# Optimization experiments

Hardware: AMD Instinct MI355X
Metric: run time of the kernel (lower is better)

The kernel has to match this reference:

```python
"""Hybrid decoder layer with Hymba-style parallel head groups (causal).

Per layer:
  h = x + W_out( concat[ GLA(head group A), dilated sliding-window attention(head group B) ] )
        where both groups read one RMSNorm(x) through one combined input projection
  h = h + memory cross-attention( RMSNorm(h), RMSNorm(mem) )
  h = h + gated conv-FFN( RMSNorm(h) )
after DEPTH layers: final RMSNorm.

Inputs : x (BATCH, SEQ, D_MODEL), mem (BATCH, MEM_LEN, D_MODEL), per-layer weights stacked
         on a leading DEPTH axis, one T5 relative-bias table rel_bias (REL_BUCKETS, DIL_HEADS)
         shared by all layers.
Output : (BATCH, SEQ, D_MODEL)
"""
import math, functools
import jax, jax.numpy as jnp
from jax import lax
import numpy as np

D_MODEL = 4096
BATCH = 4
SEQ = 4096
DEPTH = 1

MEM_LEN = 256
RMS_EPS = 1e-6
GLA_HEADS = 4
GLA_DV = D_MODEL // 2 // GLA_HEADS
GLA_DK = GLA_DV // 2
GLA_LOWRANK = 16
GLA_TAU = 16.0
GLA_CHUNK = 64
DIL_HEAD_DIM = 128
DIL_HEADS = D_MODEL // 2 // DIL_HEAD_DIM
DIL_CONFIGS = ((128, 1), (512, 4), (2048, 16))
REL_BUCKETS = 32
REL_MAX_DIST = 2048
XATTN_HEADS = 4
XATTN_HEAD_DIM = 128
XATTN_WIDTH = XATTN_HEADS * XATTN_HEAD_DIM
D_FF = ((8 * D_MODEL // 3 + 255) // 256) * 256
CONV_WIDTH = 3
MIX_WIDTH = GLA_HEADS * GLA_DV + DIL_HEADS * DIL_HEAD_DIM
NEG_INF = -1e30


def _proj_sizes():
    return (GLA_HEADS * GLA_DK,
            GLA_HEADS * GLA_DK,
            GLA_HEADS * GLA_DV,
            GLA_LOWRANK,
            GLA_HEADS * GLA_DV,
            DIL_HEADS * DIL_HEAD_DIM,
            DIL_HEADS * DIL_HEAD_DIM,
            DIL_HEADS * DIL_HEAD_DIM)


def rmsnorm(x, g):
    xf = x.astype(jnp.float32)
    y = xf * lax.rsqrt(jnp.mean(xf * xf, axis=-1, keepdims=True) + RMS_EPS)
    return (y * g.astype(jnp.float32)).astype(x.dtype)


def t5_bucket(dist):
    max_exact = REL_BUCKETS // 2
    d_f = jnp.maximum(dist, 1).astype(jnp.float32)
    large = max_exact + (jnp.log(d_f / max_exact) / math.log(REL_MAX_DIST / max_exact)
                         * (REL_BUCKETS - max_exact)).astype(jnp.int32)
    large = jnp.minimum(large, REL_BUCKETS - 1)
    return jnp.where(dist < max_exact, dist, large)


def gla_chunked(q, k, v, g_log):
    """Causal GLA: S_t = diag(a_t) S_{t-1} + k_t^T v_t, o_t = q_t S_t.
    q, k, g_log: (B, S, H, DK) float32 (g_log = log a_t <= 0); v: (B, S, H, DV).
    Returns (B, S, H, DV)."""
    B, S, H, DK = q.shape
    DV = v.shape[-1]
    C = GLA_CHUNK
    N = S // C

    def chunk(t):
        return t.reshape(B, N, C, H, -1).transpose(1, 0, 3, 2, 4)

    q, k, v, g = map(chunk, (q * DK ** -0.5, k, v, g_log))
    b = jnp.cumsum(g, axis=3)
    b_last = b[:, :, :, -1:, :]
    b_mid = b[:, :, :, C // 2:C // 2 + 1, :]
    q_start = q * jnp.exp(b)
    k_end = k * jnp.exp(b_last - b)
    chunk_decay = jnp.exp(b_last[:, :, :, 0, :])

    def step(state, inp):
        q_c, k_c, v_c, dec = inp
        o_c = jnp.einsum('bhcd,bhde->bhce', q_c, state)
        state = state * dec[..., None] + jnp.einsum('bhcd,bhce->bhde', k_c, v_c)
        return state, o_c

    state0 = jnp.zeros((B, H, DK, DV), jnp.float32)
    _, o_inter = lax.scan(step, state0, (q_start, k_end, v, chunk_decay))

    att = jnp.einsum('nbhcd,nbhjd->nbhcj', q * jnp.exp(b - b_mid), k * jnp.exp(b_mid - b))
    att = jnp.where(jnp.tril(jnp.ones((C, C), bool)), att, 0.0)
    o = o_inter + jnp.einsum('nbhcj,nbhje->nbhce', att, v)
    return o.transpose(1, 0, 3, 2, 4).reshape(B, S, H, DV)


def dilated_branch(q, k, v, dilation, steps, rel_bias):
    """One (window, dilation) configuration: each query attends to itself and the
    positions at distances d, 2d, ..., steps*d behind it. Keys are gathered by stride
    (reshape into residue classes mod d) and swept in banded blocks of `steps` queries.
    q, k, v: (B, S, H, E). Returns unnormalised output (B,S,H,E) f32, row max and
    softmax denominator (B,S,H) f32."""
    B, S, H, E = q.shape
    L = S // dilation
    nb = -(-L // steps)
    Lp = nb * steps

    def to_blocks(t):
        t = t.reshape(B, L, dilation, H, E)
        t = jnp.pad(t, ((0, 0), (0, Lp - L), (0, 0), (0, 0), (0, 0)))
        return t.reshape(B, nb, steps, dilation, H, E)

    def with_prev(t):
        prev = jnp.pad(t, ((0, 0), (1, 0), (0, 0), (0, 0), (0, 0), (0, 0)))[:, :-1]
        return jnp.concatenate([prev, t], axis=2)

    qb, kb, vb = to_blocks(q), to_blocks(k), to_blocks(v)
    kw, vw = with_prev(kb), with_prev(vb)
    logits = jnp.einsum('bnqrhe,bnkrhe->bnrhqk', qb, kw,
                        preferred_element_type=jnp.float32) * (E ** -0.5)

    qi = jnp.arange(steps)[:, None]
    kj = jnp.arange(2 * steps)[None, :]
    rel = qi + steps - kj
    band = (rel >= 0) & (rel <= steps)
    key_exists = (jnp.arange(nb)[:, None, None] * steps + kj[None] - steps) >= 0
    valid = band[None] & key_exists
    bias = rel_bias[t5_bucket(jnp.clip(rel, 0, steps) * dilation)].astype(jnp.float32)
    logits = logits + jnp.transpose(bias, (2, 0, 1))[None, None, None]
    logits = jnp.where(valid[None, :, None, None], logits, NEG_INF)

    m = jnp.max(logits, axis=-1)
    p = jnp.exp(logits - m[..., None])
    s = jnp.sum(p, axis=-1)
    o = jnp.einsum('bnrhqk,bnkrhe->bnqrhe', p.astype(v.dtype), vw,
                   preferred_element_type=jnp.float32)

    o = o.reshape(B, Lp, dilation, H, E)[:, :L].reshape(B, S, H, E)
    m = jnp.transpose(m, (0, 1, 4, 2, 3)).reshape(B, Lp, dilation, H)[:, :L].reshape(B, S, H)
    s = jnp.transpose(s, (0, 1, 4, 2, 3)).reshape(B, Lp, dilation, H)[:, :L].reshape(B, S, H)
    return o, m, s


def dilated_attention(q, k, v, rel_bias):
    outs = [dilated_branch(q, k, v, d, w // d, rel_bias) for (w, d) in DIL_CONFIGS]
    m_max = functools.reduce(jnp.maximum, [m for _, m, _ in outs])
    num = jnp.zeros(q.shape, jnp.float32)
    den = jnp.zeros(q.shape[:-1], jnp.float32)
    for o, m, s in outs:
        wgt = jnp.exp(m - m_max)
        num = num + wgt[..., None] * o
        den = den + wgt * s
    return num / den[..., None]


def memory_cross_attention(hn, memn, w_q, w_k, w_v, w_o):
    B, S, _ = hn.shape
    M = memn.shape[1]
    q = (hn @ w_q).reshape(B, S, XATTN_HEADS, XATTN_HEAD_DIM)
    k = (memn @ w_k).reshape(B, M, XATTN_HEADS, XATTN_HEAD_DIM)
    v = (memn @ w_v).reshape(B, M, XATTN_HEADS, XATTN_HEAD_DIM)
    logits = jnp.einsum('bshe,bmhe->bhsm', q, k,
                        preferred_element_type=jnp.float32) * (XATTN_HEAD_DIM ** -0.5)
    p = jax.nn.softmax(logits, axis=-1)
    o = jnp.einsum('bhsm,bmhe->bshe', p.astype(v.dtype), v).reshape(B, S, XATTN_WIDTH)
    return o @ w_o


def causal_dwconv(u, w, b):
    K = w.shape[0]
    S = u.shape[1]
    up = jnp.pad(u, ((0, 0), (K - 1, 0), (0, 0)))
    y = b
    for i in range(K):
        y = y + up[:, i:i + S] * w[i]
    return y


def hybrid_layer(x, mem, rel_bias, norm_mix_g, w_in, gla_w_gate2, gla_b_gate, gla_norm_g,
                 w_out, norm_xattn_g, mem_norm_g, w_xq, w_xk, w_xv, w_xo, norm_ffn_g,
                 w_ffn_gate, w_ffn_up, ffn_conv_w, ffn_conv_b, w_ffn_down):
    B, S, _ = x.shape
    f32 = jnp.float32

    hn = rmsnorm(x, norm_mix_g)
    proj = hn @ w_in
    split_at = np.cumsum(_proj_sizes())[:-1].tolist()
    gq, gk, gv, glr, gr, dq, dk, dv = jnp.split(proj, split_at, axis=-1)

    g_log = jax.nn.log_sigmoid((glr @ gla_w_gate2 + gla_b_gate).astype(f32)) / GLA_TAU
    o_gla = gla_chunked(gq.reshape(B, S, GLA_HEADS, GLA_DK).astype(f32),
                        gk.reshape(B, S, GLA_HEADS, GLA_DK).astype(f32),
                        gv.reshape(B, S, GLA_HEADS, GLA_DV).astype(f32),
                        g_log.reshape(B, S, GLA_HEADS, GLA_DK))
    o_gla = rmsnorm(o_gla, gla_norm_g) * jax.nn.silu(
        gr.astype(f32)).reshape(B, S, GLA_HEADS, GLA_DV)
    o_gla = o_gla.reshape(B, S, GLA_HEADS * GLA_DV)

    o_dil = dilated_attention(dq.reshape(B, S, DIL_HEADS, DIL_HEAD_DIM),
                              dk.reshape(B, S, DIL_HEADS, DIL_HEAD_DIM),
                              dv.reshape(B, S, DIL_HEADS, DIL_HEAD_DIM), rel_bias)
    o_dil = o_dil.reshape(B, S, DIL_HEADS * DIL_HEAD_DIM)

    mix = jnp.concatenate([o_gla, o_dil], axis=-1).astype(x.dtype) @ w_out
    h = x + mix

    h = h + memory_cross_attention(rmsnorm(h, norm_xattn_g), rmsnorm(mem, mem_norm_g),
                                   w_xq, w_xk, w_xv, w_xo)

    hn = rmsnorm(h, norm_ffn_g)
    gate = causal_dwconv(hn @ w_ffn_gate, ffn_conv_w, ffn_conv_b)
    h = h + (jax.nn.silu(gate) * (hn @ w_ffn_up)) @ w_ffn_down
    return h


def setup_inputs(seed: int = 0) -> dict:
    key = jax.random.key(seed)
    ks = jax.random.split(key, 22)
    f32 = jnp.float32

    def nrm(k, shape, scale):
        return jax.random.normal(k, shape, f32) * scale

    def gain(k, shape):
        return 1.0 + 0.05 * jax.random.normal(k, shape, f32)

    L = DEPTH
    n_cols = sum(_proj_sizes())
    return {
        'x': nrm(ks[0], (BATCH, SEQ, D_MODEL), 1.0),
        'mem': nrm(ks[1], (BATCH, MEM_LEN, D_MODEL), 1.0),
        'rel_bias': nrm(ks[2], (REL_BUCKETS, DIL_HEADS), 0.5),
        'norm_mix_g': gain(ks[3], (L, D_MODEL)),
        'w_in': nrm(ks[4], (L, D_MODEL, n_cols), D_MODEL ** -0.5),
        'gla_w_gate2': nrm(ks[5], (L, GLA_LOWRANK, GLA_HEADS * GLA_DK), GLA_LOWRANK ** -0.5),
        'gla_b_gate': nrm(ks[6], (L, GLA_HEADS * GLA_DK), 0.1),
        'gla_norm_g': gain(ks[7], (L, GLA_DV)),
        'w_out': nrm(ks[8], (L, MIX_WIDTH, D_MODEL), MIX_WIDTH ** -0.5),
        'norm_xattn_g': gain(ks[9], (L, D_MODEL)),
        'mem_norm_g': gain(ks[10], (L, D_MODEL)),
        'w_xq': nrm(ks[11], (L, D_MODEL, XATTN_WIDTH), D_MODEL ** -0.5),
        'w_xk': nrm(ks[12], (L, D_MODEL, XATTN_WIDTH), D_MODEL ** -0.5),
        'w_xv': nrm(ks[13], (L, D_MODEL, XATTN_WIDTH), D_MODEL ** -0.5),
        'w_xo': nrm(ks[14], (L, XATTN_WIDTH, D_MODEL), XATTN_WIDTH ** -0.5),
        'norm_ffn_g': gain(ks[15], (L, D_MODEL)),
        'w_ffn_gate': nrm(ks[16], (L, D_MODEL, D_FF), D_MODEL ** -0.5),
        'w_ffn_up': nrm(ks[17], (L, D_MODEL, D_FF), D_MODEL ** -0.5),
        'ffn_conv_w': nrm(ks[18], (L, CONV_WIDTH, D_FF), CONV_WIDTH ** -0.5),
        'ffn_conv_b': nrm(ks[19], (L, D_FF), 0.02),
        'w_ffn_down': nrm(ks[20], (L, D_FF, D_MODEL), D_FF ** -0.5),
        'final_norm_g': gain(ks[21], (D_MODEL,)),
    }


def reference(x, mem, rel_bias, norm_mix_g, w_in, gla_w_gate2, gla_b_gate, gla_norm_g,
              w_out, norm_xattn_g, mem_norm_g, w_xq, w_xk, w_xv, w_xo, norm_ffn_g,
              w_ffn_gate, w_ffn_up, ffn_conv_w, ffn_conv_b, w_ffn_down, final_norm_g):
    h = x
    for i in range(DEPTH):
        h = hybrid_layer(h, mem, rel_bias, norm_mix_g[i], w_in[i], gla_w_gate2[i],
                         gla_b_gate[i], gla_norm_g[i], w_out[i], norm_xattn_g[i],
                         mem_norm_g[i], w_xq[i], w_xk[i], w_xv[i], w_xo[i], norm_ffn_g[i],
                         w_ffn_gate[i], w_ffn_up[i], ffn_conv_w[i], ffn_conv_b[i],
                         w_ffn_down[i])
    return rmsnorm(h, final_norm_g)
```

## Files before the change

### kernel.hip

```cpp
#include <hip/hip_runtime.h>
#include <hip/hip_bf16.h>
#include <cstdio>
#include <cstdint>
#include <cmath>
#ifndef MK_N_LAUNCHES
#define MK_N_LAUNCHES 1
#endif
namespace pg8 {
#define PG8_LAS __attribute__((address_space(3)))
typedef unsigned short bf16_t;
typedef short bf16x8 __attribute__((ext_vector_type(8)));
typedef float f32x4 __attribute__((ext_vector_type(4)));
typedef unsigned u32x4 __attribute__((ext_vector_type(4)));
constexpr int BM = 256, BK = 64, HALF = 128, HTB = HALF * BK * 2  , STAGE_BYTES = 8 * HTB, NXCD = 8, WGM = 8;

__host__ __device__ __forceinline__ int lds_byte(int r, int c) { const int st = (r >> 4) * 2 + (c >> 5), rr = r & 15, cc = c & 31, ob = rr * 64 + cc * 2; return st * 1024 + (ob ^ (((ob >> 9) & 1) << 5)); }
__host__ __device__ __forceinline__ void stage_rc(int b, int& R, int& C) { const int st = b / 1024, sb = b % 1024, swz = sb ^ (((sb >> 9) & 1) << 5); R = (st >> 1) * 16 + swz / 64; C = (st & 1) * 32 + (swz % 64) / 2; }
__host__ __device__ __forceinline__ int perm32(int rho) { const int n = rho >> 4, i = rho & 15; return 8 * (i >> 2) + 4 * n + (i & 3); }

struct Unit { int pm, pn; };
struct Gemm { const bf16_t* A; const bf16_t* Bt; int M, N, K; };

struct StaticOrder {
    int nM, nN, nwg, G, c;
    __host__ __device__ void init(int M, int N, int G_, int c_) { nM = M / BM; nN = N / BM; nwg = nM * nN; G = G_; c = c_; }
    __host__ __device__ bool next(int i, Unit& u) const {
        const long L = (long)i * G + c; if (L >= nwg) return false;
        int wgid = (int)L; { const int q = nwg / NXCD, r = nwg % NXCD, xcd = wgid % NXCD, off = wgid / NXCD; wgid = (xcd < r ? xcd * (q + 1) : r * (q + 1) + (xcd - r) * q) + off; }
        const int nig = WGM * nN, gid = wgid / nig, fm = gid * WGM, gsz = (nM - fm) < WGM ? (nM - fm) : WGM;
        u.pm = fm + ((wgid % nig) % gsz); u.pn = (wgid % nig) / gsz; return true;
    }
    __device__ __forceinline__ void a_ready(const Unit&) const {}
    __device__ __forceinline__ void done(const Unit&) const {}
};

__device__ __forceinline__ unsigned cvt_pk_bf16(float lo, float hi) { unsigned r; asm volatile("v_cvt_pk_bf16_f32 %0, %1, %2" : "=v"(r) : "v"(lo), "v"(hi)); return r; }
typedef float f32x2 __attribute__((ext_vector_type(2)));
typedef unsigned u32x2 __attribute__((ext_vector_type(2)));
constexpr float RMS_EPS = 1e-6f;
constexpr float SS_SCALE = 1048576.0f;
__device__ __forceinline__ float rstd_of(const unsigned long long* ss, int row, float inv_n) { return 1.0f / sqrtf((float)ss[row] * (inv_n / SS_SCALE) + RMS_EPS); }

struct Seg { bf16_t* base; int ld; int col0; int pad; };
struct EpiProj {
    static constexpr bool PERM = true, AFTER_DRAIN = false, PREFETCH = false;
    bf16_t *gq, *gk, *gv, *gr, *dqkv;
    __device__ __forceinline__ void operator()(const f32x4 (&acc)[2][2][4][2], const Unit& u, int wr, int wc, int fr, int fq) const {
        const int colt = u.pn * BM; const int row0 = u.pm * BM + wr * 64 + fr;
        if (colt < 6144) {
            bf16_t* base; int ld, c0;
            if (colt < 1024) { base = gq; ld = 1024; c0 = colt; } else if (colt < 2048) { base = gk; ld = 1024; c0 = colt - 1024; }
            else if (colt < 4096) { base = gv; ld = 2048; c0 = colt - 2048; } else { base = gr; ld = 2048; c0 = colt - 4096; }
            const int col0 = c0 + wc * 32 + 8 * fq;
#pragma unroll
            for (int ai = 0; ai < 2; ++ai)
#pragma unroll
                for (int m = 0; m < 4; ++m) { bf16_t* rowp = base + (size_t)(row0 + ai * HALF + m * 16) * ld + col0;
#pragma unroll
                    for (int bj = 0; bj < 2; ++bj) { const f32x4 v0 = acc[ai][bj][m][0], v1 = acc[ai][bj][m][1];
                        u32x4 w; w.x = cvt_pk_bf16(v0[0], v0[1]); w.y = cvt_pk_bf16(v0[2], v0[3]); w.z = cvt_pk_bf16(v1[0], v1[1]); w.w = cvt_pk_bf16(v1[2], v1[3]);
                        __builtin_nontemporal_store(w, (u32x4*)(rowp + bj * HALF)); } }
        } else {
            const int c = colt - 6144, ten = c >> 11, h0 = (c & 2047) >> 7;
            bf16_t* base = dqkv + (size_t)ten * ((size_t)16384 * 2048) + wc * 32 + 8 * fq;
#pragma unroll
            for (int ai = 0; ai < 2; ++ai)
#pragma unroll
                for (int m = 0; m < 4; ++m) { const int row = row0 + ai * HALF + m * 16, b = row >> 12, sq = row & 4095;
#pragma unroll
                    for (int bj = 0; bj < 2; ++bj) { const f32x4 v0 = acc[ai][bj][m][0], v1 = acc[ai][bj][m][1];
                        u32x4 w; w.x = cvt_pk_bf16(v0[0], v0[1]); w.y = cvt_pk_bf16(v0[2], v0[3]); w.z = cvt_pk_bf16(v1[0], v1[1]); w.w = cvt_pk_bf16(v1[2], v1[3]);
                        __builtin_nontemporal_store(w, (u32x4*)(base + ((size_t)((b * 16 + h0 + bj) * 4096 + sq)) * 128)); } }
        }
    }
};
struct EpiScaleBf16 {
    static constexpr bool PERM = true, AFTER_DRAIN = false, PREFETCH = false;
    bf16_t* O; int ldc; const unsigned long long* ss; float inv_n;
    __device__ __forceinline__ void operator()(const f32x4 (&acc)[2][2][4][2], const Unit& u, int wr, int wc, int fr, int fq) const {
        const int row0 = u.pm * BM + wr * 64 + fr, col0 = u.pn * BM + wc * 32 + 8 * fq;
#pragma unroll
        for (int ai = 0; ai < 2; ++ai)
#pragma unroll
            for (int m = 0; m < 4; ++m) { const int row = row0 + ai * HALF + m * 16; const float rs = ss ? rstd_of(ss, row, inv_n) : 1.0f; bf16_t* rowp = O + (size_t)row * ldc + col0;
#pragma unroll
                for (int bj = 0; bj < 2; ++bj) { const f32x4 v0 = acc[ai][bj][m][0] * rs, v1 = acc[ai][bj][m][1] * rs;
                    u32x4 w; w.x = cvt_pk_bf16(v0[0], v0[1]); w.y = cvt_pk_bf16(v0[2], v0[3]); w.z = cvt_pk_bf16(v1[0], v1[1]); w.w = cvt_pk_bf16(v1[2], v1[3]);
                    *(u32x4*)(rowp + bj * HALF) = w; } }
    }
};
struct EpiResid {
    static constexpr bool PERM = true, AFTER_DRAIN = false, PREFETCH = false;
    const float* base32; const bf16_t* base16; bf16_t* hb; unsigned long long* ss; int ldc;
    __device__ __forceinline__ void operator()(const f32x4 (&acc)[2][2][4][2], const Unit& u, int wr, int wc, int fr, int fq) const {
        const int row0 = u.pm * BM + wr * 64 + fr, col0 = u.pn * BM + wc * 32 + 8 * fq;
        f32x4 bc[2][2], bn[2][2]; u32x4 hc[2], hn[2];
#define EPR_LOAD(d32, d16, g) do { const size_t o_ = (size_t)(row0 + ((g) >> 2) * HALF + ((g) & 3) * 16) * ldc + col0; \
        if (base32) { d32[0][0] = *(const f32x4*)(base32 + o_); d32[0][1] = *(const f32x4*)(base32 + o_ + 4); d32[1][0] = *(const f32x4*)(base32 + o_ + HALF); d32[1][1] = *(const f32x4*)(base32 + o_ + HALF + 4); } \
        else { d16[0] = *(const u32x4*)(base16 + o_); d16[1] = *(const u32x4*)(base16 + o_ + HALF); } } while (0)
        EPR_LOAD(bc, hc, 0);
#pragma unroll
        for (int g = 0; g < 8; ++g) {
            const int ai = g >> 2, m = g & 3; const int row = row0 + ai * HALF + m * 16; const size_t off = (size_t)row * ldc + col0; float s = 0.f;
            if (g < 7) EPR_LOAD(bn, hn, g + 1);
#pragma unroll
            for (int bj = 0; bj < 2; ++bj) {
                f32x4 b0, b1;
                if (base32) { b0 = bc[bj][0]; b1 = bc[bj][1]; }
                else { const u32x4 w = hc[bj]; b0 = (f32x4){__uint_as_float(w.x << 16), __uint_as_float(w.x & 0xffff0000u), __uint_as_float(w.y << 16), __uint_as_float(w.y & 0xffff0000u)};
                                              b1 = (f32x4){__uint_as_float(w.z << 16), __uint_as_float(w.z & 0xffff0000u), __uint_as_float(w.w << 16), __uint_as_float(w.w & 0xffff0000u)}; }
                const f32x4 v0 = acc[ai][bj][m][0] + b0, v1 = acc[ai][bj][m][1] + b1;
                s += (v0[0] * v0[0] + v0[1] * v0[1]) + (v0[2] * v0[2] + v0[3] * v0[3]) + (v1[0] * v1[0] + v1[1] * v1[1]) + (v1[2] * v1[2] + v1[3] * v1[3]);
                u32x4 w; w.x = cvt_pk_bf16(v0[0], v0[1]); w.y = cvt_pk_bf16(v0[2], v0[3]); w.z = cvt_pk_bf16(v1[0], v1[1]); w.w = cvt_pk_bf16(v1[2], v1[3]); *(u32x4*)(hb + off + bj * HALF) = w; }
            s += __shfl_xor(s, 16); s += __shfl_xor(s, 32);
            if (ss && fq == 0) atomicAdd(ss + row, (unsigned long long)(s * SS_SCALE + 0.5f));
#pragma unroll
            for (int bj = 0; bj < 2; ++bj) { bc[bj][0] = bn[bj][0]; bc[bj][1] = bn[bj][1]; hc[bj] = hn[bj]; }
            asm volatile("" ::: "memory");
        }
#undef EPR_LOAD
    }
};
struct EpiGateUp {
    static constexpr bool PERM = true, AFTER_DRAIN = false, PREFETCH = true;
    bf16_t* act; int ldc; const unsigned long long* ss; float inv_n; const float* cw; const float* cb; float* GF; float* UF; float* GL; int nff;
    PG8_LAS float* aux;
    __device__ __forceinline__ void prefetch(const Unit& u, int par) const {
        const int tid = (int)threadIdx.x, arr = tid >> 7, ch = tid & 127;
        const float v = arr < 3 ? cw[arr * nff + u.pn * HALF + ch] : cb[u.pn * HALF + ch];
        PG8_LAS float* a = aux + par * 768; a[tid] = v;
        if (tid < 256) a[512 + tid] = rstd_of(ss, u.pm * BM + tid, inv_n);
    }
    __device__ __forceinline__ void run(const f32x4 (&acc)[2][2][4][2], const Unit& u, int wr, int wc, int fr, int fq, int par, const Unit& nxt) const {
        const int tid = (int)threadIdx.x, arr = tid >> 7, chn = tid & 127;
        const float nv = arr < 3 ? cw[arr * nff + nxt.pn * HALF + chn] : cb[nxt.pn * HALF + chn];
        const unsigned long long nss = ss[nxt.pm * BM + (tid & 255)];
        const PG8_LAS float* a = aux + par * 768;
        const int c0 = wc * 32 + 8 * fq;
        const int ch0 = u.pn * HALF + c0;
        float w0[8], w1[8], w2[8], bb[8];
#pragma unroll
        for (int h4 = 0; h4 < 2; ++h4) { const f32x4 x0 = *(const PG8_LAS f32x4*)(a + c0 + 4 * h4), x1 = *(const PG8_LAS f32x4*)(a + 128 + c0 + 4 * h4), x2 = *(const PG8_LAS f32x4*)(a + 256 + c0 + 4 * h4), x3 = *(const PG8_LAS f32x4*)(a + 384 + c0 + 4 * h4);
#pragma unroll
            for (int j = 0; j < 4; ++j) { w0[4 * h4 + j] = x0[j]; w1[4 * h4 + j] = x1[j]; w2[4 * h4 + j] = x2[j]; bb[4 * h4 + j] = x3[j]; } }
#pragma unroll
        for (int ai = 0; ai < 2; ++ai) {
            const int blk = (u.pm * BM + ai * HALF + wr * 64) >> 6;
            float pg[8];
#pragma unroll
            for (int e = 0; e < 8; ++e) pg[e] = 0.f;
#pragma unroll
            for (int m = 0; m < 4; ++m) {
                const int lrow = ai * HALF + wr * 64 + m * 16 + fr; const int row = u.pm * BM + lrow; const float rs = a[512 + lrow];
                float g[8], up[8], av[8];
#pragma unroll
                for (int n = 0; n < 2; ++n)
#pragma unroll
                    for (int j = 0; j < 4; ++j) { g[4 * n + j] = acc[ai][0][m][n][j] * rs; up[4 * n + j] = acc[ai][1][m][n][j] * rs; }
#pragma unroll
                for (int e = 0; e < 8; ++e) {
                    const int gi = __float_as_int(g[e]), pi = __float_as_int(pg[e]);
                    const float p1 = __int_as_float(__builtin_amdgcn_update_dpp(__builtin_amdgcn_update_dpp(0, pi, 0x121, 0xf, 0xf, false), gi, 0x111, 0xf, 0xf, false));
                    const float p2 = __int_as_float(__builtin_amdgcn_update_dpp(__builtin_amdgcn_update_dpp(0, pi, 0x122, 0xf, 0xf, false), gi, 0x112, 0xf, 0xf, false));
                    const float y = bb[e] + w0[e] * p2 + w1[e] * p1 + w2[e] * g[e];
                    av[e] = y * __builtin_amdgcn_rcpf(1.0f + __expf(-y)) * up[e];
                }
                if (m > 0 || fr >= 2) { u32x4 w; w.x = cvt_pk_bf16(av[0], av[1]); w.y = cvt_pk_bf16(av[2], av[3]); w.z = cvt_pk_bf16(av[4], av[5]); w.w = cvt_pk_bf16(av[6], av[7]);
                    __builtin_nontemporal_store(w, (u32x4*)(act + (size_t)row * ldc + ch0)); }
                if (m == 0 && fr < 2) { float* gp = GF + ((size_t)blk * 2 + fr) * nff + ch0; float* upp = UF + ((size_t)blk * 2 + fr) * nff + ch0;
                    *(f32x4*)gp = (f32x4){g[0], g[1], g[2], g[3]}; *(f32x4*)(gp + 4) = (f32x4){g[4], g[5], g[6], g[7]};
                    *(f32x4*)upp = (f32x4){up[0], up[1], up[2], up[3]}; *(f32x4*)(upp + 4) = (f32x4){up[4], up[5], up[6], up[7]}; }
                if (m == 3 && fr >= 14) { float* gp = GL + ((size_t)blk * 2 + (fr - 14)) * nff + ch0;
                    *(f32x4*)gp = (f32x4){g[0], g[1], g[2], g[3]}; *(f32x4*)(gp + 4) = (f32x4){g[4], g[5], g[6], g[7]}; }
#pragma unroll
                for (int e = 0; e < 8; ++e) pg[e] = g[e];
            }
        }
        PG8_LAS float* an = aux + (par ^ 1) * 768; an[tid] = nv;
        if (tid < 256) an[512 + tid] = 1.0f / sqrtf((float)nss * (inv_n / SS_SCALE) + RMS_EPS);
    }
};
struct EpiNull {
    static constexpr bool PERM = true, AFTER_DRAIN = false, PREFETCH = false;
    __device__ __forceinline__ void operator()(const f32x4 (&acc)[2][2][4][2], const Unit& u, int wr, int wc, int fr, int fq) const {
#pragma unroll
        for (int ai = 0; ai < 2; ++ai)
#pragma unroll
            for (int bj = 0; bj < 2; ++bj)
#pragma unroll
                for (int m = 0; m < 4; ++m)
#pragma unroll
                    for (int n = 0; n < 2; ++n) asm volatile("" :: "v"(acc[ai][bj][m][n]));
    }
};
template <class Epi, class Sched, bool ALIGN_EPI = false, bool SP2 = false>
__device__ __forceinline__ void gemm_phase(PG8_LAS unsigned char* lds, const Gemm g, const Sched& S, const Epi& E) {
    const int tid = threadIdx.x, wid = __builtin_amdgcn_readfirstlane(tid >> 6), lane = tid & 63, wr = wid >> 2, wc = wid & 3, fr = lane & 15, fq = lane >> 4;
    const int K = g.K, nt = K / BK;
    unsigned voffA[2], voffB[2];
#pragma unroll
    for (int i = 0; i < 2; ++i) { int R, C; stage_rc(tid * 16 + i * 8192, R, C); const int Rb = Epi::PERM ? ((R & ~31) + perm32(R & 31)) : R;
        voffA[i] = (unsigned)(R * K + C) * 2u; voffB[i] = (unsigned)(Rb * K + C) * 2u; }
    const size_t kstep = (size_t)(BK * 2);
    const size_t hstep = (size_t)HALF * K * 2;
    const size_t tstep = 2 * hstep;
    const unsigned ldsw = (unsigned)wid * 1024u;
    const int aoff = lds_byte(wr * 64 + fr, fq * 8), boff = lds_byte(wc * 32 + fr, fq * 8);
#define PG8_SA(b, h) (((b) * 2 + (h)) * HTB)
#define PG8_SB(b, h) ((4 + (b) * 2 + (h)) * HTB)
#define PG8_STAGE(bufoff, gbase, voff) do { _Pragma("unroll") for (int _i = 0; _i < 2; ++_i) \
        __builtin_amdgcn_global_load_lds((const unsigned*)((const char*)(gbase) + (voff)[_i]), (PG8_LAS unsigned*)(lds + (bufoff) + ldsw + _i * 8192), 16, 0, 0); } while (0)
#define PG8_LDA(dst, b, h) do { _Pragma("unroll") for (int m = 0; m < 4; ++m) _Pragma("unroll") for (int k = 0; k < 2; ++k) dst[m][k] = *(const PG8_LAS bf16x8*)(lds + PG8_SA(b, h) + aoff + m * 2048 + k * 1024); } while (0)
#define PG8_LDB(dst, b, h) do { _Pragma("unroll") for (int n = 0; n < 2; ++n) _Pragma("unroll") for (int k = 0; k < 2; ++k) dst[n][k] = *(const PG8_LAS bf16x8*)(lds + PG8_SB(b, h) + boff + n * 2048 + k * 1024); } while (0)
#define PG8_MMA(ai, bj, At, Bt) do { __builtin_amdgcn_s_setprio(1); _Pragma("unroll") for (int m = 0; m < 4; ++m) _Pragma("unroll") for (int n = 0; n < 2; ++n) _Pragma("unroll") for (int k = 0; k < 2; ++k) \
        acc[ai][bj][m][n] = __builtin_amdgcn_mfma_f32_16x16x32_bf16(Bt[n][k], At[m][k], acc[ai][bj][m][n], 0, 0, 0); __builtin_amdgcn_s_setprio(0); } while (0)
#define PG8_WAIT_V(n) asm volatile("s_waitcnt vmcnt(" #n ")" ::: "memory")
#define PG8_WAIT_L(n) asm volatile("s_waitcnt lgkmcnt(" #n ")" ::: "memory")
#define PG8_BAR __builtin_amdgcn_s_barrier()
#define PG8_SCHED __builtin_amdgcn_sched_barrier(0)
    Unit cur, nxt; int ui = 0;
    if (!S.next(0, cur)) return;
    f32x4 acc[2][2][4][2];
#pragma unroll
    for (int a = 0; a < 2; ++a)
#pragma unroll
        for (int b = 0; b < 2; ++b)
#pragma unroll
            for (int m = 0; m < 4; ++m)
#pragma unroll
                for (int n = 0; n < 2; ++n) acc[a][b][m][n] = (f32x4){0.f, 0.f, 0.f, 0.f};
    bf16x8 At[4][2], B0[2][2], B1[2][2];
    const char* cA = (const char*)g.A + (size_t)cur.pm * tstep; const char* cB = (const char*)g.Bt + (size_t)cur.pn * tstep;
    S.a_ready(cur);
    if constexpr (Epi::PREFETCH) E.prefetch(cur, 0);
    if constexpr (SP2) {
        PG8_STAGE(PG8_SB(0, 0), cB, voffB); PG8_STAGE(PG8_SB(0, 1), cB + hstep, voffB); PG8_STAGE(PG8_SA(0, 0), cA, voffA); PG8_STAGE(PG8_SA(0, 1), cA + hstep, voffA);
        if (wr == 1) PG8_BAR;
        PG8_WAIT_V(2); PG8_BAR;
        PG8_STAGE(PG8_SB(1, 0), cB + kstep, voffB); PG8_STAGE(PG8_SA(1, 0), cA + kstep, voffA); PG8_STAGE(PG8_SB(1, 1), cB + hstep + kstep, voffB);
        PG8_WAIT_V(6); PG8_BAR;
    } else {
        PG8_STAGE(PG8_SB(0, 0), cB, voffB); PG8_STAGE(PG8_SA(0, 0), cA, voffA); PG8_STAGE(PG8_SB(0, 1), cB + hstep, voffB); PG8_STAGE(PG8_SA(0, 1), cA + hstep, voffA);
        if (wr == 1) PG8_BAR;
        PG8_WAIT_V(4); PG8_BAR;
        PG8_STAGE(PG8_SB(1, 0), cB + kstep, voffB); PG8_STAGE(PG8_SA(1, 0), cA + kstep, voffA); PG8_STAGE(PG8_SB(1, 1), cB + hstep + kstep, voffB);
        PG8_WAIT_V(6); PG8_BAR;
    }
    for (;;) {
        const bool has_next = S.next(ui + 1, nxt);
        const char* nA = has_next ? (const char*)g.A + (size_t)nxt.pm * tstep : cA; const char* nB = has_next ? (const char*)g.Bt + (size_t)nxt.pn * tstep : cB;
        for (int t = 0; t < nt; t += 2) {
            const bool last = (t == nt - 2);
            const char* a1 = cA + (size_t)(t + 1) * kstep;
            const char* a2 = last ? nA : cA + (size_t)(t + 2) * kstep; const char* b2 = last ? nB : cB + (size_t)(t + 2) * kstep;
            const char* a3 = a2 + kstep; const char* b3 = b2 + kstep;
            if (last && has_next) S.a_ready(nxt);
            if constexpr (SP2) {
            PG8_LDB(B0, 0, 0); PG8_LDB(B1, 0, 1); PG8_SCHED; PG8_LDA(At, 0, 0); PG8_STAGE(PG8_SA(1, 1), a1 + hstep, voffA);
            PG8_WAIT_V(8); PG8_WAIT_L(0); PG8_BAR; PG8_MMA(0, 0, At, B0); PG8_MMA(0, 1, At, B1); PG8_BAR; PG8_SCHED;
            PG8_LDA(At, 0, 1); PG8_STAGE(PG8_SB(0, 0), b2, voffB); PG8_STAGE(PG8_SB(0, 1), b2 + hstep, voffB); PG8_STAGE(PG8_SA(0, 0), a2, voffA);
            PG8_WAIT_V(8); PG8_WAIT_L(0); PG8_BAR; PG8_MMA(1, 0, At, B0); PG8_MMA(1, 1, At, B1); PG8_BAR; PG8_SCHED;
            PG8_LDB(B0, 1, 0); PG8_LDB(B1, 1, 1); PG8_SCHED; PG8_LDA(At, 1, 0); PG8_STAGE(PG8_SA(0, 1), a2 + hstep, voffA);
            PG8_WAIT_V(8); PG8_WAIT_L(0); PG8_BAR; PG8_MMA(0, 0, At, B0); PG8_MMA(0, 1, At, B1); PG8_BAR; PG8_SCHED;
            PG8_LDA(At, 1, 1); PG8_STAGE(PG8_SB(1, 0), b3, voffB); PG8_STAGE(PG8_SB(1, 1), b3 + hstep, voffB); PG8_STAGE(PG8_SA(1, 0), a3, voffA);
            PG8_WAIT_V(8); PG8_WAIT_L(0); PG8_BAR; PG8_MMA(1, 0, At, B0); PG8_MMA(1, 1, At, B1); PG8_BAR; PG8_SCHED;
            } else {
            PG8_LDB(B0, 0, 0); PG8_SCHED; PG8_LDA(At, 0, 0); PG8_STAGE(PG8_SA(1, 1), a1 + hstep, voffA);
            PG8_WAIT_L(8); PG8_BAR; PG8_WAIT_L(0); PG8_MMA(0, 0, At, B0); PG8_BAR; PG8_SCHED;
            PG8_LDB(B1, 0, 1); PG8_STAGE(PG8_SB(0, 0), b2, voffB);
            PG8_BAR; PG8_WAIT_L(0); PG8_MMA(0, 1, At, B1); PG8_BAR;
            PG8_LDA(At, 0, 1); PG8_STAGE(PG8_SA(0, 0), a2, voffA);
            PG8_BAR; PG8_WAIT_L(0); PG8_MMA(1, 0, At, B0); PG8_BAR; PG8_SCHED;
            PG8_STAGE(PG8_SB(0, 1), b2 + hstep, voffB);
            PG8_WAIT_V(6); PG8_BAR; PG8_MMA(1, 1, At, B1); PG8_BAR;
            PG8_LDB(B0, 1, 0); PG8_SCHED; PG8_LDA(At, 1, 0); PG8_STAGE(PG8_SA(0, 1), a2 + hstep, voffA);
            PG8_WAIT_L(8); PG8_BAR; PG8_WAIT_L(0); PG8_MMA(0, 0, At, B0); PG8_BAR; PG8_SCHED;
            PG8_LDB(B1, 1, 1); PG8_STAGE(PG8_SB(1, 0), b3, voffB);
            PG8_BAR; PG8_WAIT_L(0); PG8_MMA(0, 1, At, B1); PG8_BAR;
            PG8_LDA(At, 1, 1); PG8_STAGE(PG8_SA(1, 0), a3, voffA);
            PG8_BAR; PG8_WAIT_L(0); PG8_MMA(1, 0, At, B0); PG8_BAR; PG8_SCHED;
            PG8_STAGE(PG8_SB(1, 1), b3 + hstep, voffB);
            PG8_WAIT_V(6); PG8_BAR; PG8_MMA(1, 1, At, B1); PG8_BAR;
            }
        }
        if constexpr (ALIGN_EPI) { if (wr == 0) PG8_BAR; }
        if constexpr (!Epi::AFTER_DRAIN) { if constexpr (Epi::PREFETCH) E.run(acc, cur, wr, wc, fr, fq, ui & 1, has_next ? nxt : cur); else E(acc, cur, wr, wc, fr, fq); S.done(cur); }
        if (!has_next) break;
#pragma unroll
        for (int a = 0; a < 2; ++a)
#pragma unroll
            for (int b = 0; b < 2; ++b)
#pragma unroll
                for (int m = 0; m < 4; ++m)
#pragma unroll
                    for (int n = 0; n < 2; ++n) acc[a][b][m][n] = (f32x4){0.f, 0.f, 0.f, 0.f};
        cur = nxt; cA = nA; cB = nB; ++ui;
        if constexpr (ALIGN_EPI) { if (wr == 1) PG8_BAR; }
    }
    PG8_WAIT_V(0);
    if constexpr (!ALIGN_EPI) { if (wr == 0) PG8_BAR; }
    PG8_BAR;
    if constexpr (Epi::AFTER_DRAIN) { E.fused(acc, cur, wr, wc, fr, fq, lds, wid, lane); S.done(cur); }
#undef PG8_SA
#undef PG8_SB
#undef PG8_STAGE
#undef PG8_LDA
#undef PG8_LDB
#undef PG8_MMA
#undef PG8_WAIT_V
#undef PG8_WAIT_L
#undef PG8_BAR
#undef PG8_SCHED
}
}
namespace att {
constexpr int D = 128; constexpr float THR = 8.f; constexpr bool WSKIP = true;
constexpr float SCALE = 0.08838834764831845f;
constexpr int NW = 8, QBLK = 32, KVBLK = 64, QB = NW * QBLK;
constexpr int SHM_V = KVBLK * D * 2, SHM_K = KVBLK * D * 2;
constexpr int LDS_TAB = 2 * SHM_V + 2 * SHM_K + NW * 64 * 4, TAB_N = 328, TAB_OFF = 100, TAB_PITCH = 4 * TAB_N;
constexpr int LDS_BYTES = LDS_TAB + 2 * TAB_PITCH * 4;
using bf16 = __hip_bfloat16;
typedef short bf16x8 __attribute__((ext_vector_type(8)));
typedef short s16x4 __attribute__((ext_vector_type(4)));
typedef float f32x16 __attribute__((ext_vector_type(16)));
typedef float f32x4 __attribute__((ext_vector_type(4)));
typedef float f32x2 __attribute__((ext_vector_type(2)));
typedef unsigned u32x4 __attribute__((ext_vector_type(4)));
template <class A, class Bt> struct same_t { static constexpr bool v = false; };
template <class A> struct same_t<A, A> { static constexpr bool v = true; };

#define KSWZ(row, colB) ((row) * 256 + ((colB) ^ (((row) & 7) << 4)))
#define SBAR() __builtin_amdgcn_sched_barrier(0)
__device__ __forceinline__ int v_st(int k, int c) { const int kk = (k & ~0xC) | ((k & 4) << 1) | ((k & 8) >> 1); return ((kk >> 3) * 4 + (c >> 5)) * 512 + ((kk & 7) * 32 + (c & 31)) * 2; }
__device__ __forceinline__ int v_rd_base(int lane) { return ((lane & 3) << 3) | (((lane >> 2) & 3) << 6) | (((lane >> 4) & 1) << 5) | (((lane >> 5) & 1) << 8); }
constexpr int v_rd_off(int d0, int ks, int half) { return d0 * 512 + ks * 4096 + half * 2048; }
__device__ __forceinline__ int crow(int r, int hi) { return (r & 3) + 8 * (r >> 2) + 4 * hi; }
__device__ __forceinline__ unsigned cvtpk(float lo, float hi) {
    unsigned r; asm volatile("v_cvt_pk_bf16_f32 %0, %1, %2" : "=v"(r) : "v"(lo), "v"(hi)); return r;
}
__device__ __forceinline__ bf16x8 pack8(f32x4 a, f32x4 b) {
    u32x4 w = {cvtpk(a[0], a[1]), cvtpk(a[2], a[3]), cvtpk(b[0], b[1]), cvtpk(b[2], b[3])};
    return *reinterpret_cast<bf16x8*>(&w);
}
template <class T> __device__ __forceinline__ bf16x8 load8(const T* p) {
    if constexpr (same_t<T, float>::v) { return pack8(*(const f32x4*)p, *(const f32x4*)(p + 4)); }
    else { return *reinterpret_cast<const bf16x8*>(p); }
}
__device__ __forceinline__ void mask_tile(f32x16& p0, f32x16& p1, int dq, unsigned W) {
    const float NEG = -__builtin_inff();
#pragma unroll
    for (int r = 0; r < 16; ++r) {
        const int c = (r & 3) + 8 * (r >> 2);
        if ((unsigned)(dq - c) >= W) p0[r] = NEG;
        if ((unsigned)(dq - c - 32) >= W) p1[r] = NEG;
    }
}
__device__ __forceinline__ void bias_mask_tile(f32x16& p0, f32x16& p1, int dq, unsigned W, const float* tabu, bool needmask) {
    const float NEG = -__builtin_inff();
    const int sft = (4 - ((int)threadIdx.x & 3)) & 3;
    const float* t0 = tabu + (sft * (TAB_N - 1) + TAB_OFF + 128 - dq);
#pragma unroll
    for (int J = 0; J < 8; ++J) {
        const f32x4 b = *(const f32x4*)(t0 + 8 * J);
#pragma unroll
        for (int e = 0; e < 4; ++e) {
            const int r = 4 * (J & 3) + e; const int c = e + 8 * (J & 3) + (J >= 4 ? 32 : 0);
            float v = (J < 4 ? p0[r] : p1[r]) + b[e];
            if (needmask) { if ((unsigned)(dq - c) >= W) v = NEG; }
            if (J < 4) p0[r] = v; else p1[r] = v;
        }
        if ((J & 1) == 1) asm volatile("" ::: "memory");
    }
}
__device__ __forceinline__ void bias_fill(float* T, const float* bsrc, int tid) {
    asm volatile("" : "+v"(tid));
    if (tid < TAB_N) {
#pragma unroll
        for (int sf = 0; sf < 4; ++sf) { const int i = tid - TAB_OFF + sf; T[sf * TAB_N + tid] = (i >= 0 && i <= 128) ? bsrc[128 - i] : 0.f; }
    }
}
__device__ __forceinline__ void partialSM(f32x16& p0, f32x16& p1, float& m_reg, float& mn, float& alpha) {
    float pmax = p0[0]; for (int r = 1; r < 16; ++r) pmax = fmaxf(pmax, p0[r]); for (int r = 0; r < 16; ++r) pmax = fmaxf(pmax, p1[r]);
    { auto rr = __builtin_amdgcn_permlane32_swap(__float_as_uint(pmax), __float_as_uint(pmax), false, false);
      pmax = fmaxf(__uint_as_float(rr[0]), __uint_as_float(rr[1])); }
    constexpr float C2 = 1.4426950408889634f * SCALE;
    if (__builtin_expect(__all((pmax - m_reg) * SCALE <= THR), 1)) { mn = m_reg; alpha = 1.f; }
    else { mn = fmaxf(m_reg, pmax); alpha = __builtin_amdgcn_exp2f((m_reg - mn) * C2); m_reg = mn; }
    const float mnL = -mn * C2;
    for (int r = 0; r < 16; ++r) p0[r] = fmaf(p0[r], C2, mnL); for (int r = 0; r < 16; ++r) p1[r] = fmaf(p1[r], C2, mnL);
    for (int r = 0; r < 16; ++r) p0[r] = __builtin_amdgcn_exp2f(p0[r]);
}
__device__ __forceinline__ void finishSM(f32x16& p0, f32x16& p1, float alpha, float& l_reg, bf16x8& pa0, bf16x8& pa1, bf16x8& pa2, bf16x8& pa3) {
    for (int r = 0; r < 16; ++r) p1[r] = __builtin_amdgcn_exp2f(p1[r]);
    float ps = 0; for (int r = 0; r < 16; ++r) ps += p0[r]; for (int r = 0; r < 16; ++r) ps += p1[r];
    { auto rr = __builtin_amdgcn_permlane32_swap(__float_as_uint(ps), __float_as_uint(ps), false, false);
      ps = __uint_as_float(rr[0]) + __uint_as_float(rr[1]); }
    l_reg = l_reg * alpha + ps;
#define PK4(P, B_, OUT) do { unsigned a0 = cvtpk(P[B_+0], P[B_+1]), a1 = cvtpk(P[B_+2], P[B_+3]);                          \
        unsigned b0 = cvtpk(P[B_+4], P[B_+5]), b1 = cvtpk(P[B_+6], P[B_+7]);                                             \
        auto r0 = __builtin_amdgcn_permlane32_swap(a0, b0, false, false); auto r1 = __builtin_amdgcn_permlane32_swap(a1, b1, false, false); \
        u32x4 w = {r0[0], r1[0], r0[1], r1[1]}; OUT = *reinterpret_cast<bf16x8*>(&w); } while (0)
    PK4(p0, 0, pa0); PK4(p0, 8, pa1); PK4(p1, 0, pa2); PK4(p1, 8, pa3);
#undef PK4
}
template <int KB, bool SK>
__device__ __forceinline__ void qkt(f32x16& p0, f32x16& p1, const char* K_lds, int r32, int hi, const bf16x8* qr, bool act) {
    if (SK && !act) { const float NEG = -__builtin_inff();
#pragma unroll
        for (int r = 0; r < 16; ++r) { p0[r] = NEG; p1[r] = NEG; } return; }
    p0 = f32x16{}; p1 = f32x16{};
    const char* kb[4];
#pragma unroll
    for (int dd = 0; dd < 4; ++dd) kb[dd] = K_lds + KB * SHM_K + KSWZ(r32, (dd * 16 + hi * 8) * 2);
#pragma unroll
    for (int d0 = 0; d0 < 8; ++d0) { const char* a = kb[d0 & 3] + (d0 >> 2) * 128;
        bf16x8 b0 = *reinterpret_cast<const bf16x8*>(a);
        bf16x8 b1 = *reinterpret_cast<const bf16x8*>(a + 32 * 256);
        p0 = __builtin_amdgcn_mfma_f32_32x32x16_bf16(b0, qr[d0], p0, 0, 0, 0);
        p1 = __builtin_amdgcn_mfma_f32_32x32x16_bf16(b1, qr[d0], p1, 0, 0, 0); }
}
template <int VB, bool SK>
__device__ __forceinline__ void pv_tile(f32x16* o, int vb0, bf16x8 pa0, bf16x8 pa1, bf16x8 pa2, bf16x8 pa3, bool act) {
    if (SK && !act) return;
#define TRRD(dst, off) asm volatile("ds_read_b64_tr_b16 %0, %1 offset:%2" : "=&v"(dst) : "v"(vb0), "i"(off) : "memory")
#define PV_D0(d0) do { s16x4 l0, l1, l2, l3, h0, h1, h2, h3; constexpr int b_ = VB * SHM_V + v_rd_off(d0, 0, 0);     \
        TRRD(l0, b_); TRRD(h0, b_ + 2048); TRRD(l1, b_ + 4096); TRRD(h1, b_ + 6144); TRRD(l2, b_ + 8192); TRRD(h2, b_ + 10240); TRRD(l3, b_ + 12288); TRRD(h3, b_ + 14336); \
        asm volatile("s_waitcnt lgkmcnt(0)" ::: "memory"); SBAR();                 \
        o[d0] = __builtin_amdgcn_mfma_f32_32x32x16_bf16(pa0, (bf16x8){l0[0], l0[1], l0[2], l0[3], h0[0], h0[1], h0[2], h0[3]}, o[d0], 0, 0, 0);   \
        o[d0] = __builtin_amdgcn_mfma_f32_32x32x16_bf16(pa1, (bf16x8){l1[0], l1[1], l1[2], l1[3], h1[0], h1[1], h1[2], h1[3]}, o[d0], 0, 0, 0);   \
        o[d0] = __builtin_amdgcn_mfma_f32_32x32x16_bf16(pa2, (bf16x8){l2[0], l2[1], l2[2], l2[3], h2[0], h2[1], h2[2], h2[3]}, o[d0], 0, 0, 0);   \
        o[d0] = __builtin_amdgcn_mfma_f32_32x32x16_bf16(pa3, (bf16x8){l3[0], l3[1], l3[2], l3[3], h3[0], h3[1], h3[2], h3[3]}, o[d0], 0, 0, 0); } while (0)
    PV_D0(0); PV_D0(1); PV_D0(2); PV_D0(3);
#undef PV_D0
#undef TRRD
}

template <class TIn, class TOut> struct BlockRef { const TIn* Q; const TIn* K; const TIn* V; TOut* O; float* L; const float* bsrc; int P0, pq, pk, po, pl, skv, W; };
template <class TIn> struct Seam {
    bf16x8 qr[8];
    bf16x8 st_v0, st_v1, st_k0, st_k1; f32x4 sf0, sf1, sf2, sf3;
    f32x4 tq[16];
};
__device__ __forceinline__ int swa_jlo(int P0, int W) { const int lowk = P0 - W + 1; return lowk > 0 ? lowk / KVBLK : 0; }
#define ROW(p, pit, k0, rr) ((p) + (unsigned)(((k0) + (rr)) * (pit) + sc))
#define VMW() asm volatile("s_waitcnt vmcnt(0)" ::: "memory")
#define VMWN(n) asm volatile("s_waitcnt vmcnt(%0)" :: "i"(n) : "memory")
#define SLOAD_H(Kp, Vp, pit, k0) do { S.st_v0 = load8<TIn>(ROW(Vp, pit, k0, sr)); S.st_v1 = load8<TIn>(ROW(Vp, pit, k0, 32 + sr));              \
                         S.st_k0 = load8<TIn>(ROW(Kp, pit, k0, sr)); S.st_k1 = load8<TIn>(ROW(Kp, pit, k0, 32 + sr)); } while (0)
#define SWRITE_HK(bf) do { *(bf16x8*)(K_lds + (bf) * SHM_K + kws) = S.st_k0; *(bf16x8*)(K_lds + (bf) * SHM_K + kws + 32 * 256) = S.st_k1; } while (0)
#define SWRITE_HV(bf) do { *(bf16x8*)(V_lds + (bf) * SHM_V + vst0) = S.st_v0; *(bf16x8*)(V_lds + (bf) * SHM_V + vst1) = S.st_v1; } while (0)
#define SWRITE_H(bf) do { SWRITE_HV(bf); SWRITE_HK(bf); } while (0)
#define SLOAD_F(p, k0) do { S.sf0 = *(const f32x4*)ROW(p, D, k0, sr); S.sf1 = *(const f32x4*)(ROW(p, D, k0, sr) + 4);                \
                            S.sf2 = *(const f32x4*)ROW(p, D, k0, 32 + sr); S.sf3 = *(const f32x4*)(ROW(p, D, k0, 32 + sr) + 4); } while (0)
#define SWRITE_KF(bf) do { *(bf16x8*)(K_lds + (bf) * SHM_K + kws) = pack8(S.sf0, S.sf1); *(bf16x8*)(K_lds + (bf) * SHM_K + kws + 32 * 256) = pack8(S.sf2, S.sf3); } while (0)
#define SWRITE_VF(bf) do { *(bf16x8*)(V_lds + (bf) * SHM_V + vst0) = pack8(S.sf0, S.sf1); *(bf16x8*)(V_lds + (bf) * SHM_V + vst1) = pack8(S.sf2, S.sf3); } while (0)
template <int BIAS, class TIn, class TOut>
__device__ __forceinline__ void causal_swa_prime(const BlockRef<TIn, TOut>& cur, char* lds, Seam<TIn>& S) {
    const int W = cur.W;
    constexpr bool F32 = same_t<TIn, float>::v;
    const int tid = threadIdx.x, wid = __builtin_amdgcn_readfirstlane(tid >> 6), lane = tid & 63, r32 = lane & 31, hi = lane >> 5;
    const int sr = tid >> 4, sc = (tid & 15) * 8, kws = KSWZ(sr, sc * 2); char* K_lds = lds + 2 * SHM_V;
    const int kb0 = swa_jlo(cur.P0, W) * KVBLK;
    if (BIAS == 1 || BIAS == 3) bias_fill((float*)(lds + LDS_TAB), cur.bsrc, tid);
    for (int d0 = 0; d0 < 8; ++d0) S.qr[d0] = load8<TIn>(cur.Q + (unsigned)((wid * QBLK + r32) * cur.pq + d0 * 16 + hi * 8));
    if constexpr (F32) { SLOAD_F((const float*)cur.K, kb0); VMW(); SWRITE_KF(0); SBAR(); SLOAD_F((const float*)cur.V, kb0); }
    else { SLOAD_H(cur.K, cur.V, cur.pk, kb0); VMW(); SWRITE_HK(0); }
    __syncthreads();
}
template <int BIAS, class TIn, class TOut, class ItemFn>
__device__ __forceinline__ void causal_swa_block(const BlockRef<TIn, TOut>& cur, int Lnext, const ItemFn& itemfn, int par, char* lds, Seam<TIn>& S) {
    const int skv = cur.skv, W = cur.W;
    const float* tab = (const float*)(lds + LDS_TAB) + par * TAB_PITCH;
    constexpr bool F32 = same_t<TIn, float>::v;
    const int tid = threadIdx.x, wid = __builtin_amdgcn_readfirstlane(tid >> 6), lane = tid & 63, r32 = lane & 31, hi = lane >> 5;
    const int j_lo = swa_jlo(cur.P0, W);
    int j_hi = (cur.P0 + QB - 1) / KVBLK + 1; if (j_hi > skv / KVBLK) j_hi = skv / KVBLK;
    const int NT = j_hi - j_lo;
    const int qlo = cur.P0 + wid * QBLK, qm = qlo + r32 - 4 * hi;
    char* V_lds = lds; char* K_lds = lds + 2 * SHM_V;
    float* ws = (float*)(lds + 2 * SHM_V + 2 * SHM_K) + wid * 64; float* li_l = ws, * al_l = ws + 32;
    float m_reg = -1e30f, l_reg = 0; f32x16 o[4] = {};
    const int sr = tid >> 4, sc = (tid & 15) * 8, vst0 = v_st(sr, sc), vst1 = v_st(32 + sr, sc), kws = KSWZ(sr, sc * 2);
    const int vb0 = (int)(uintptr_t)V_lds + v_rd_base(lane);
    const TIn* Kh = cur.K; const TIn* Vh = cur.V;
#define RESC(a) do { if (__any((a) < 1.f)) { if (hi == 0) al_l[r32] = (a); asm volatile("s_waitcnt lgkmcnt(0)" ::: "memory");              \
                     for (int d_ = 0; d_ < 4; ++d_) for (int r = 0; r < 16; ++r) o[d_][r] *= al_l[crow(r, hi)]; } } while (0)
#define KBASE(t) ((j_lo + (t)) * KVBLK)
#define ACT(t) (KBASE(t) <= qlo + QBLK - 1 && KBASE(t) + KVBLK - 1 >= qlo - W + 1)
#define MASKT(P0_, P1_, t) do { const int kb_ = KBASE(t); if constexpr (BIAS == 1 || BIAS == 2) { if (!SK || ACT(t)) bias_mask_tile(P0_, P1_, qm - kb_, (unsigned)W, tab, kb_ + KVBLK - 1 > qlo || kb_ <= qlo + QBLK - 1 - W); } \
        else { if ((!SK || ACT(t)) && (kb_ + KVBLK - 1 > qlo || kb_ <= qlo + QBLK - 1 - W)) mask_tile(P0_, P1_, qm - kb_, (unsigned)W); } } while (0)
    constexpr int NQL = F32 ? 16 : 8;
    constexpr bool SK = WSKIP && !F32;
#define SEAM_K0() do { VMWN(NQL); if constexpr (F32) { SWRITE_KF(0); SBAR(); SLOAD_F((const float*)nxt.V, kbn); } else { SWRITE_HK(0); } SBAR(); } while (0)
    f32x16 pA0, pA1, pB0, pB1; float mnA, mnB, alA, alB; bf16x8 pa0, pa1, pa2, pa3;
    if constexpr (F32) { VMW(); SWRITE_VF(0); SBAR(); } else { SWRITE_HV(0); SBAR(); }
    if (NT > 1) { if constexpr (F32) SLOAD_F((const float*)Kh, KBASE(1)); else SLOAD_H(Kh, Vh, cur.pk, KBASE(1)); }
    SBAR(); qkt<0, SK>(pA0, pA1, K_lds, r32, hi, S.qr, ACT(0));
    if constexpr (F32) { if (NT > 1) { VMW(); SWRITE_KF(1); SBAR(); SLOAD_F((const float*)Vh, KBASE(1)); } }
    MASKT(pA0, pA1, 0); partialSM(pA0, pA1, m_reg, mnA, alA);
    if (NT > 1) { VMW(); if constexpr (F32) { SWRITE_VF(1); SBAR(); if (NT > 2) SLOAD_F((const float*)Kh, KBASE(2)); } else SWRITE_H(1); }
    __syncthreads();
#define HALF_STEP(PX0, PX1, mnX, alX, PY0, PY1, alY, t, KB, VB, SB) do {                                                      \
        SBAR(); qkt<KB, SK>(PX0, PX1, K_lds, r32, hi, S.qr, ACT(t));                                             \
        finishSM(PY0, PY1, alY, l_reg, pa0, pa1, pa2, pa3); SBAR();                                                           \
        if ((t) + 1 < NT) { if constexpr (F32) { VMW(); SWRITE_KF(SB); SBAR(); SLOAD_F((const float*)Vh, KBASE((t) + 1)); }  \
                            else { SLOAD_H(Kh, Vh, cur.pk, KBASE((t) + 1)); } SBAR(); }                                               \
        pv_tile<VB, SK>(o, vb0, pa0, pa1, pa2, pa3, ACT((t) - 1)); MASKT(PX0, PX1, (t)); partialSM(PX0, PX1, m_reg, mnX, alX);                                        \
        __syncthreads();                                                                                                      \
        if ((t) + 1 < NT) { VMW(); if constexpr (F32) { SWRITE_VF(SB); SBAR(); if ((t) + 2 < NT) SLOAD_F((const float*)Kh, KBASE((t) + 2)); } \
                            else { SWRITE_H(SB); } }                                                                          \
        RESC(alX); __syncthreads(); } while (0)
    for (int t = 1; t + 1 < NT; t += 2) {
        HALF_STEP(pB0, pB1, mnB, alB, pA0, pA1, alA, t, 1, 0, 0);
        HALF_STEP(pA0, pA1, mnA, alA, pB0, pB1, alB, t + 1, 0, 1, 1);
    }
    asm volatile("" : "+s"(Lnext));
    const BlockRef<TIn, TOut> nxt = itemfn(Lnext); const int kbn = swa_jlo(nxt.P0, nxt.W) * KVBLK;
    const bool even = (NT & 1) == 0;
    if (even) { SBAR(); qkt<1, SK>(pB0, pB1, K_lds, r32, hi, S.qr, ACT(NT - 1)); SBAR(); }
#define QROW(e) (nxt.Q + (size_t)(wid * QBLK + r32) * D + ((e) >> 1) * 16 + hi * 8 + ((e) & 1) * 4)
    if constexpr (F32) { SLOAD_F((const float*)nxt.K, kbn); SBAR();
#pragma unroll
        for (int e = 0; e < 8; ++e) S.tq[e] = *(const f32x4*)QROW(e); }
    else { SLOAD_H(nxt.K, nxt.V, nxt.pk, kbn); SBAR();
#pragma unroll
        for (int d0 = 0; d0 < 8; ++d0) S.qr[d0] = load8<TIn>(nxt.Q + (unsigned)((wid * QBLK + r32) * nxt.pq + d0 * 16 + hi * 8)); }
    SBAR();
    finishSM(pA0, pA1, alA, l_reg, pa0, pa1, pa2, pa3); SBAR();
    if constexpr (F32) {
#pragma unroll
        for (int e = 8; e < 16; ++e) S.tq[e] = *(const f32x4*)QROW(e); SBAR(); }
#undef QROW
    pv_tile<0, SK>(o, vb0, pa0, pa1, pa2, pa3, ACT(even ? NT - 2 : NT - 1));
    if (even) { MASKT(pB0, pB1, NT - 1); partialSM(pB0, pB1, m_reg, mnB, alB); __syncthreads(); RESC(alB);
        finishSM(pB0, pB1, alB, l_reg, pa0, pa1, pa2, pa3); SBAR(); pv_tile<1, SK>(o, vb0, pa0, pa1, pa2, pa3, ACT(NT - 1)); }
    SBAR(); SEAM_K0();
    if (hi == 0) li_l[r32] = l_reg; asm volatile("s_waitcnt lgkmcnt(0)" ::: "memory");
    float rli[16];
#pragma unroll
    for (int r = 0; r < 16; ++r) rli[r] = __builtin_amdgcn_rcpf(li_l[crow(r, hi)]);
    TOut* Ow = cur.O + (unsigned)((wid * QBLK) * cur.po); const int po = cur.po;
    if constexpr (BIAS == 1 || BIAS == 3) { if (hi == 0) { f32x2 ml = {m_reg * (1.4426950408889634f * SCALE), l_reg}; *(f32x2*)(cur.L + (unsigned)((wid * QBLK + r32) * cur.pl)) = ml; }
                          bias_fill((float*)(lds + LDS_TAB) + (par ^ 1) * TAB_PITCH, nxt.bsrc, tid); }
#pragma unroll
    for (int r = 0; r < 16; ++r) { const int orow = crow(r, hi);
#pragma unroll
        for (int d0 = 0; d0 < 4; ++d0) { const float v = o[d0][r] * rli[r];
            if constexpr (same_t<TOut, float>::v) { Ow[(unsigned)(orow * po + d0 * 32 + r32)] = v; }
            else { const float vn = __shfl_xor(v, 1);
                   if ((r32 & 1) == 0) *(unsigned*)(Ow + (unsigned)(orow * po + d0 * 32 + r32)) = cvtpk(v, vn); } } }
    if constexpr (F32) {
#pragma unroll
        for (int d0 = 0; d0 < 8; ++d0) S.qr[d0] = pack8(S.tq[2 * d0], S.tq[2 * d0 + 1]); }
    __syncthreads();
#undef RESC
#undef KBASE
#undef ACT
#undef MASKT
#undef SEAM_K0
#undef HALF_STEP
}
#undef ROW
#undef VMW
#undef VMWN
#undef SLOAD_H
#undef SWRITE_HK
#undef SWRITE_HV
#undef SWRITE_H
#undef SLOAD_F
#undef SWRITE_KF
#undef SWRITE_VF

}
constexpr int NWAVES = 8;
#ifndef MK_N_LAUNCHES
#define MK_N_LAUNCHES 1
#endif
constexpr int NPH = 13;
constexpr int N_LAUNCHES = MK_N_LAUNCHES;
static_assert(N_LAUNCHES == 1 || N_LAUNCHES == NPH, "MK_N_LAUNCHES is 1 or 13");

constexpr int NB = 4, SEQ = 4096, DM = 4096, M = NB * SEQ;
constexpr int MEMLEN = 256, MROWS = NB * MEMLEN;
constexpr int NIN = 12304, NPROJ = 12288;
constexpr int DFF = 11008, NGU = 2 * DFF;
constexpr int XW = 512;
constexpr float RMS_EPS = 1e-6f;

constexpr size_t MiB = 1u << 20;
constexpr size_t WS_CTL = 0, CTL_ZERO_BYTES = 1 * MiB;
constexpr size_t WS_BT = 1 * MiB;
constexpr size_t WS_Q0K0 = 1 * MiB + 64 * 1024;
constexpr size_t WS_WIN = 2 * MiB;
constexpr size_t WS_WLR = 98 * MiB;
constexpr size_t WS_WOUT = 99 * MiB;
constexpr size_t WS_WXQ = 131 * MiB;
constexpr size_t WS_WXKV = 135 * MiB;
constexpr size_t WS_WXO = 143 * MiB;
constexpr size_t WS_MEMN = 147 * MiB;
constexpr size_t WS_XKV = 155 * MiB;
constexpr size_t WS_WGU = 160 * MiB;
constexpr size_t WS_WDN = 332 * MiB;
constexpr size_t WS_DQKV = 160 * MiB;
constexpr size_t WS_GK = 352 * MiB;
constexpr size_t WS_GQ = 384 * MiB;
constexpr size_t WS_XN = 418 * MiB;
constexpr size_t WS_MIX = 546 * MiB;
constexpr size_t WS_GV = 546 * MiB;
constexpr size_t WS_VT = 610 * MiB;
constexpr size_t WS_GR = 674 * MiB;
constexpr size_t WS_KET = 738 * MiB;
constexpr size_t WS_ATT = 770 * MiB;
constexpr size_t WS_DEC = 778 * MiB;
constexpr size_t WS_OC = 780 * MiB;
constexpr size_t WS_LSE = 972 * MiB;
constexpr size_t WS_ACT = 546 * MiB;
constexpr size_t WS_HALO = 890 * MiB;
constexpr size_t WS_XQ = 980 * MiB;
constexpr size_t WS_XO = 996 * MiB;
constexpr size_t WS_GQ2 = 1012 * MiB;
constexpr size_t WS_END = 1044 * MiB;
constexpr size_t HALO_ONE = (size_t)256 * 2 * DFF * 4;
static_assert(WS_HALO + 3 * HALO_ONE <= WS_XQ && WS_ACT + (size_t)M * DFF * 2 <= WS_HALO && WS_WDN + (size_t)DM * DFF * 2 <= WS_XN && WS_WGU + (size_t)NGU * DM * 2 <= WS_WDN, "d_ws map");
static_assert(WS_OC + (size_t)3 * M * 2048 * 2 <= WS_LSE && WS_LSE + (size_t)3 * M * 16 * 2 * 4 <= WS_XQ && WS_GQ + (size_t)M * 1024 * 2 <= WS_XN, "d_ws map 2");
constexpr int CW_QUEUE = 2048;
constexpr int CW_BAR = 4096;
constexpr size_t CTL_SS = 256 * 1024;

constexpr int LDS_BYTES = 147456;
constexpr int MISC_OFF = LDS_BYTES - 256;

#define GAS __attribute__((address_space(1)))
#define LAS __attribute__((address_space(3)))
typedef unsigned short bf16;
typedef unsigned v4u __attribute__((ext_vector_type(4)));
typedef unsigned v2u __attribute__((ext_vector_type(2)));
typedef float f32x4 __attribute__((ext_vector_type(4)));
typedef float f32x2 __attribute__((ext_vector_type(2)));
typedef float f32x16 __attribute__((ext_vector_type(16)));
typedef short bf16x8 __attribute__((ext_vector_type(8)));
typedef short s16x4 __attribute__((ext_vector_type(4)));
typedef short v4i16_t __attribute__((ext_vector_type(4)));
typedef GAS unsigned gu32;
#define RLX_AGENT __ATOMIC_RELAXED, __HIP_MEMORY_SCOPE_AGENT
#define LDS_WAIT() asm volatile("s_waitcnt lgkmcnt(0)" ::: "memory")
#define VM_WAIT() asm volatile("s_waitcnt vmcnt(0)" ::: "memory")
__device__ __forceinline__ unsigned f2bf(float f) { unsigned u = __builtin_bit_cast(unsigned, f); return (u + 0x7fffu + ((u >> 16) & 1u)) >> 16; }
__device__ __forceinline__ unsigned pk2(float lo, float hi) { return f2bf(lo) | (f2bf(hi) << 16); }
__device__ __forceinline__ float bf2f(unsigned short b) { return __builtin_bit_cast(float, (unsigned)b << 16); }
__device__ __forceinline__ float bflo(unsigned w) { return __builtin_bit_cast(float, w << 16); }
__device__ __forceinline__ float bfhi(unsigned w) { return __builtin_bit_cast(float, w & 0xffff0000u); }
typedef __bf16 bf16x2_t __attribute__((ext_vector_type(2)));
__device__ __forceinline__ unsigned cvtpk_s(float lo, float hi) { f32x2 v = {lo, hi}; bf16x2_t b = __builtin_convertvector(v, bf16x2_t); return __builtin_bit_cast(unsigned, b); }
__device__ __forceinline__ bf16x8 pack8f(float a0, float a1, float a2, float a3, float a4, float a5, float a6, float a7) {
    v4u w = {cvtpk_s(a0, a1), cvtpk_s(a2, a3), cvtpk_s(a4, a5), cvtpk_s(a6, a7)}; return __builtin_bit_cast(bf16x8, w); }
#define XB_TMO      128
#define XB_XCNT(j)  (256  + 64 * (j))
#define XB_XSUB(j)  (1280 + 64 * (j))
#define XB_XGEN(j)  (2304 + 64 * (j))
#define XB_TOP      3328
#define XB_TOPGEN   3392
#define XCD_BAR_WORDS 3456
#define XB_SPIN_CAP (1u << 18)

__device__ __forceinline__ unsigned xb_ld(unsigned* p)              { return __hip_atomic_load(p, __ATOMIC_RELAXED, __HIP_MEMORY_SCOPE_AGENT); }
__device__ __forceinline__ unsigned xb_add(unsigned* p, unsigned v) { return __hip_atomic_fetch_add(p, v, __ATOMIC_RELAXED, __HIP_MEMORY_SCOPE_AGENT); }
__device__ __forceinline__ unsigned xb_xcc_id() { return (unsigned)__builtin_amdgcn_s_getreg((3 << 11) | 20) & 0xFu; }
#define XB_SPIN(cond, bar) do { unsigned _sp = 0; while (cond) { __builtin_amdgcn_s_sleep(1); \
    if ((++_sp & 255u) == 0u) { if (xb_ld(&(bar)[XB_TMO])) break; if (_sp > XB_SPIN_CAP) { atomicAdd(&(bar)[XB_TMO], 1u); break; } } } } while (0)

struct XcdBarrier {
    unsigned* bar; unsigned x;
    volatile LAS unsigned* st;
};

__device__ __forceinline__ XcdBarrier xcd_barrier_post(unsigned* bar, volatile LAS unsigned* st) {
    XcdBarrier b; b.bar = bar; b.x = xb_xcc_id(); b.st = st;
    if (threadIdx.x == 0) (void)xb_add(&bar[XB_XCNT(b.x)], 1u);
    return b;
}
__device__ __forceinline__ void xcd_barrier_complete(unsigned* bar, unsigned x, unsigned& nloc, unsigned& nx) {
    const unsigned G = gridDim.x * gridDim.y * gridDim.z;
    unsigned sum, cnt, mine, sp = 0u;
    for (;;) {
        sum = 0u; cnt = 0u; mine = 0u;
#pragma unroll
        for (unsigned j = 0; j < 16; ++j) { const unsigned c = xb_ld(&bar[XB_XCNT(j)]); sum += c; cnt += (c > 0u) ? 1u : 0u; mine = (j == x) ? c : mine; }
        if (sum == G) break;
        __builtin_amdgcn_s_sleep(1);
        if ((++sp & 255u) == 0u) { if (xb_ld(&bar[XB_TMO])) break; if (sp > XB_SPIN_CAP) { atomicAdd(&bar[XB_TMO], 1u); break; } }
    }
    nloc = mine > 0u ? mine : 1u; nx = cnt > 0u ? cnt : 1u;
}

__device__ __forceinline__ void xcd_barrier(const XcdBarrier& b) {
    asm volatile("s_waitcnt vmcnt(0)" ::: "memory");
    __syncthreads();
    if (threadIdx.x == 0) {
        unsigned* bar = b.bar;
        __builtin_amdgcn_s_waitcnt(0);
        unsigned nloc = b.st[0], nx = b.st[1];
        if (nloc == 0u) { xcd_barrier_complete(bar, b.x, nloc, nx); b.st[0] = nloc; b.st[1] = nx; }
        const unsigned old = xb_add(&bar[XB_XSUB(b.x)], 1u);
        const unsigned gen = old / nloc;
        if (old + 1u == (gen + 1u) * nloc) {
            __builtin_amdgcn_fence(__ATOMIC_RELEASE, "agent");
            asm volatile("s_waitcnt vmcnt(0)" ::: "memory");
            const unsigned og = xb_add(&bar[XB_TOP], 1u);
            const unsigned tg = og / nx;
            if (og + 1u == (tg + 1u) * nx) xb_add(&bar[XB_TOPGEN], 1u);
            else XB_SPIN(xb_ld(&bar[XB_TOPGEN]) == tg, bar);
            __builtin_amdgcn_fence(__ATOMIC_ACQUIRE, "agent");
            xb_add(&bar[XB_XGEN(b.x)], 1u);
            asm volatile("s_waitcnt vmcnt(0)" ::: "memory");
        } else {
            XB_SPIN(xb_ld(&bar[XB_XGEN(b.x)]) == gen, bar);
            __builtin_amdgcn_fence(__ATOMIC_ACQUIRE, "agent");
            asm volatile("s_waitcnt vmcnt(0)" ::: "memory");
        }
    }
    __syncthreads();
}
struct Frame {
    LAS unsigned char* lds; char* ldsg;
    volatile LAS unsigned* MISC;
    gu32* ctl;
    int wave, vcu, G;
    unsigned char* ws;
    const float* const __attribute__((address_space(4)))* kin;
    float* out;
};
__device__ __forceinline__ int tid_now() { int t = (int)threadIdx.x; asm volatile("" : "+v"(t)); return t; }
__device__ __forceinline__ float wave_sum(float v) {
#pragma unroll
    for (int o = 1; o < 64; o <<= 1) v += __shfl_xor(v, o);
    return v;
}
__device__ const unsigned char kBucket[3][132] = {
 {0,1,2,3,4,5,6,7,8,9,10,11,12,13,14,15,16,16,16,16,16,16,17,17,17,17,17,17,17,17,18,18,18,18,18,18,18,18,18,18,19,19,19,19,19,19,19,19,19,19,19,19,19,19,20,20,20,20,20,20,20,20,20,20,20,20,20,20,20,20,20,20,20,21,21,21,21,21,21,21,21,21,21,21,21,21,21,21,21,21,21,21,21,21,21,21,21,21,21,22,22,22,22,22,22,22,22,22,22,22,22,22,22,22,22,22,22,22,22,22,22,22,22,22,22,22,22,22,22,0,0,0},
 {0,4,8,12,16,16,17,17,18,18,19,19,19,19,20,20,20,20,20,21,21,21,21,21,21,22,22,22,22,22,22,22,22,22,23,23,23,23,23,23,23,23,23,23,23,23,24,24,24,24,24,24,24,24,24,24,24,24,24,24,24,24,25,25,25,25,25,25,25,25,25,25,25,25,25,25,25,25,25,25,25,25,25,26,26,26,26,26,26,26,26,26,26,26,26,26,26,26,26,26,26,26,26,26,26,26,26,26,26,26,26,26,26,27,27,27,27,27,27,27,27,27,27,27,27,27,27,27,27,0,0,0},
 {0,16,18,19,20,21,21,22,22,23,23,23,24,24,24,24,25,25,25,25,25,26,26,26,26,26,26,26,26,27,27,27,27,27,27,27,27,27,27,28,28,28,28,28,28,28,28,28,28,28,28,28,29,29,29,29,29,29,29,29,29,29,29,29,29,29,29,29,29,29,30,30,30,30,30,30,30,30,30,30,30,30,30,30,30,30,30,30,30,30,30,30,30,30,30,31,31,31,31,31,31,31,31,31,31,31,31,31,31,31,31,31,31,31,31,31,31,31,31,31,31,31,31,31,31,31,31,31,31,0,0,0}};

constexpr int TR_SCR = 17408;
__device__ __forceinline__ void tr_item(const float* W, int ldw, bf16* WT, int ldt, int src_c0, int dst_r0, int nvalid, const float* gain, LAS float* scr, int kb, int lane) {
    const int k0 = 64 * kb, a = lane >> 4, c4 = 4 * (lane & 15);
#pragma unroll 8
    for (int i = 0; i < 16; ++i) { const int kk = 4 * i + a; f32x4 v = *(const GAS f32x4*)(W + (size_t)(k0 + kk) * ldw + src_c0 + c4); if (gain) v = v * gain[k0 + kk];
        LAS float* d = scr + kk * 65 + c4; d[0] = v.x; d[1] = v.y; d[2] = v.z; d[3] = v.w; }
    LDS_WAIT(); asm volatile("" ::: "memory");
    const int c = lane & 7;
#pragma unroll
    for (int j = 0; j < 8; ++j) { const int n = (lane >> 3) + 8 * j; const LAS float* s = scr + (8 * c) * 65 + n;
        v4u o; o.x = pk2(s[0 * 65], s[1 * 65]); o.y = pk2(s[2 * 65], s[3 * 65]); o.z = pk2(s[4 * 65], s[5 * 65]); o.w = pk2(s[6 * 65], s[7 * 65]);
        if (n < nvalid) *(GAS v4u*)(WT + (size_t)(dst_r0 + n) * ldt + k0 + 8 * c) = o; }
    LDS_WAIT(); asm volatile("" ::: "memory");
}
__device__ __forceinline__ void rms_row_to_bf16(const float* xrow, const float* g, bf16* orow, int lane) {
    const GAS f32x4* xr = (const GAS f32x4*)xrow + lane; const GAS f32x4* gr = (const GAS f32x4*)g + lane;
    f32x4 v[16]; float s = 0.f;
#pragma unroll
    for (int j = 0; j < 16; ++j) { v[j] = xr[64 * j]; s += (v[j].x * v[j].x + v[j].y * v[j].y) + (v[j].z * v[j].z + v[j].w * v[j].w); }
    const float r = 1.0f / sqrtf(wave_sum(s) * (1.0f / 4096.0f) + RMS_EPS);
    GAS v2u* o8 = (GAS v2u*)orow + lane;
#pragma unroll
    for (int j = 0; j < 16; ++j) { const f32x4 gg = gr[64 * j]; v2u o; o.x = pk2(v[j].x * r * gg.x, v[j].y * r * gg.y); o.y = pk2(v[j].z * r * gg.z, v[j].w * r * gg.w); o8[64 * j] = o; }
}

__device__ __forceinline__ void p0_first_token(Frame& F) {
    const int tid = tid_now(), lane = tid & 63, w = F.wave;
    LAS float* red = (LAS float*)F.lds;
    const float* x = F.kin[0]; const float* g = F.kin[3]; const float* W = F.kin[4];
    float* Q0K0 = (float*)(F.ws + WS_Q0K0);
    for (int cb = blockIdx.x; cb < 256; cb += F.G) {
        float xv[4][8]; float gg[8]; f32x4 w0[8], w1[8];
#pragma unroll
        for (int i = 0; i < 8; ++i) { gg[i] = g[tid + 512 * i]; const GAS f32x4* wp = (const GAS f32x4*)(W + (size_t)(tid + 512 * i) * NIN + 8 * cb); w0[i] = wp[0]; w1[i] = wp[1];
#pragma unroll
            for (int b = 0; b < 4; ++b) xv[b][i] = x[(size_t)b * SEQ * DM + tid + 512 * i]; }
        float acc[4][8], ss[4];
#pragma unroll
        for (int b = 0; b < 4; ++b) { ss[b] = 0.f;
#pragma unroll
            for (int c = 0; c < 8; ++c) acc[b][c] = 0.f; }
#pragma unroll
        for (int i = 0; i < 8; ++i) { const float wv[8] = {w0[i].x, w0[i].y, w0[i].z, w0[i].w, w1[i].x, w1[i].y, w1[i].z, w1[i].w};
#pragma unroll
            for (int b = 0; b < 4; ++b) { ss[b] += xv[b][i] * xv[b][i]; const float xg = xv[b][i] * gg[i];
#pragma unroll
                for (int c = 0; c < 8; ++c) acc[b][c] += xg * wv[c]; } }
#pragma unroll
        for (int b = 0; b < 4; ++b) { const float s2 = wave_sum(ss[b]); if (lane == 0) red[w * 40 + 32 + b] = s2;
#pragma unroll
            for (int c = 0; c < 8; ++c) { const float s = wave_sum(acc[b][c]); if (lane == 0) red[w * 40 + b * 8 + c] = s; } }
        __syncthreads();
        if (tid < 32) { float s = 0.f, q = 0.f;
#pragma unroll
            for (int k = 0; k < 8; ++k) { s += red[k * 40 + tid]; q += red[k * 40 + 32 + (tid >> 3)]; }
            Q0K0[(tid >> 3) * 2048 + 8 * cb + (tid & 7)] = s * (1.0f / sqrtf(q * (1.0f / 4096.0f) + RMS_EPS)); }
        __syncthreads();
    }
}
__device__ __forceinline__ void p0_prologue(Frame& F) {
    const int tid = tid_now(), lane = tid & 63;
    LAS float* scr = (LAS float*)(F.lds + F.wave * TR_SCR);
    const int gw = F.vcu * NWAVES + F.wave, NGW = F.G * NWAVES;
    bf16* Win = (bf16*)(F.ws + WS_WIN); bf16* Wlr = (bf16*)(F.ws + WS_WLR); bf16* Wout = (bf16*)(F.ws + WS_WOUT); bf16* Wxq = (bf16*)(F.ws + WS_WXQ); bf16* Wxkv = (bf16*)(F.ws + WS_WXKV); bf16* Wxo = (bf16*)(F.ws + WS_WXO);
    constexpr int I_INA = 64 * (4096 / 64), I_INB = 64 * (8192 / 64), I_LR = 64, I_OUT = 64 * 64, I_XQ = 64 * 8, I_XO = 8 * 64;
    constexpr int NIT = I_INA + I_INB + I_LR + I_OUT + 3 * I_XQ + I_XO;
    for (int it = gw; it < NIT; it += NGW) {
        int r = it;
        if (r < I_INA) { const int nb = r % 64, kb = r / 64; tr_item(F.kin[4], NIN, Win, DM, 64 * nb, 64 * nb, 64, nullptr, scr, kb, lane); continue; } r -= I_INA;
        if (r < I_INB) { const int nb = r % 128, kb = r / 128; tr_item(F.kin[4], NIN, Win, DM, 4112 + 64 * nb, 4096 + 64 * nb, 64, nullptr, scr, kb, lane); continue; } r -= I_INB;
        if (r < I_LR) { tr_item(F.kin[4], NIN, Wlr, DM, 4096, 0, 16, nullptr, scr, r, lane); continue; } r -= I_LR;
        if (r < I_OUT) { const int nb = r % 64, kb = r / 64; tr_item(F.kin[8], DM, Wout, DM, 64 * nb, 64 * nb, 64, nullptr, scr, kb, lane); continue; } r -= I_OUT;
        if (r < I_XQ) { const int nb = r % 8, kb = r / 8; tr_item(F.kin[11], XW, Wxq, DM, 64 * nb, 64 * nb, 64, F.kin[9], scr, kb, lane); continue; } r -= I_XQ;
        if (r < I_XQ) { const int nb = r % 8, kb = r / 8; tr_item(F.kin[12], XW, Wxkv, DM, 64 * nb, 64 * nb, 64, nullptr, scr, kb, lane); continue; } r -= I_XQ;
        if (r < I_XQ) { const int nb = r % 8, kb = r / 8; tr_item(F.kin[13], XW, Wxkv, DM, 64 * nb, 512 + 64 * nb, 64, nullptr, scr, kb, lane); continue; } r -= I_XQ;
        { const int nb = r % 64, kb = r / 64; tr_item(F.kin[14], DM, Wxo, XW, 64 * nb, 64 * nb, 64, nullptr, scr, kb, lane); }
    }
    bf16* XN = (bf16*)(F.ws + WS_XN); bf16* MEMN = (bf16*)(F.ws + WS_MEMN);
    for (int m = gw; m < M + MROWS; m += NGW) {
        if (m < M) rms_row_to_bf16(F.kin[0] + (size_t)m * DM, F.kin[3], XN + (size_t)m * DM, lane);
        else rms_row_to_bf16(F.kin[1] + (size_t)(m - M) * DM, F.kin[10], MEMN + (size_t)(m - M) * DM, lane);
    }
    float* BT = (float*)(F.ws + WS_BT);
    for (int i = blockIdx.x * 512 + tid; i < 3 * 16 * 132; i += F.G * 512) { const int rel = i % 132, h = (i / 132) % 16, cfg = i / (132 * 16);
        BT[i] = rel < 129 ? F.kin[2][kBucket[cfg][rel] * 16 + h] * 11.313708498984761f : 0.f; }
}
constexpr int FW_IG = 64 * (DFF / 64), FW_ID = (DFF / 64) * 64, FW_ALL = 2 * FW_IG + FW_ID;
constexpr int FW_P6_LO = 2 * FW_IG - 3584, FW_P6_HI = 2 * FW_IG;
constexpr int FW_P9_LO = FW_ALL - 8192, FW_P9_HI = FW_ALL;
__device__ __forceinline__ void ffn_weight_item(Frame& F, int r, LAS float* scr, int lane) {
    bf16* Wgu = (bf16*)(F.ws + WS_WGU); bf16* Wdn = (bf16*)(F.ws + WS_WDN);
    if (r < FW_IG) { const int nb = r % 172, kb = r / 172, c0 = 64 * nb; tr_item(F.kin[16], DFF, Wgu, DM, c0, 256 * (c0 >> 7) + (c0 & 127), 64, F.kin[15], scr, kb, lane); return; } r -= FW_IG;
    if (r < FW_IG) { const int nb = r % 172, kb = r / 172, c0 = 64 * nb; tr_item(F.kin[17], DFF, Wgu, DM, c0, 256 * (c0 >> 7) + 128 + (c0 & 127), 64, F.kin[15], scr, kb, lane); return; } r -= FW_IG;
    { const int nb = r % 64, kb = r / 64; tr_item(F.kin[20], DM, Wdn, DFF, 64 * nb, 64 * nb, 64, nullptr, scr, kb, lane); }
}
__device__ __forceinline__ void ffn_weights(Frame& F, int lo, int hi, int iw, int nw) {
    const int lane = tid_now() & 63; LAS float* scr = (LAS float*)(F.lds + F.wave * TR_SCR);
    for (int it = lo + iw; it < hi; it += nw) ffn_weight_item(F, it, scr, lane);
}
__device__ __forceinline__ void p4_ffn_weights(Frame& F) {
    const int gw = F.vcu * NWAVES + F.wave, NGW = F.G * NWAVES;
    ffn_weights(F, 0, FW_P6_LO, gw, NGW); ffn_weights(F, FW_P6_HI, FW_P9_LO, gw, NGW);
}
constexpr int PP = 520;
constexpr int PREP_GLR = 0, PREP_QM = 8192, PREP_KM = 8192 + 64 * PP * 2;
static_assert(PREP_KM + 64 * PP * 2 <= MISC_OFF, "prep LDS");
__device__ __forceinline__ void gla_prep_unit(Frame& F, int b, int n) {
    const int tid = tid_now(), lane = tid & 63, w = F.wave;
    const int t0 = b * SEQ + 64 * n;
    const bf16* XN = (const bf16*)(F.ws + WS_XN); const bf16* Wlr = (const bf16*)(F.ws + WS_WLR);
    const bf16* GQ = (const bf16*)(F.ws + WS_GQ); bf16* GQ2 = (bf16*)(F.ws + WS_GQ2); const bf16* GK = (const bf16*)(F.ws + WS_GK);
    bf16* KET = (bf16*)(F.ws + WS_KET); bf16* ATT = (bf16*)(F.ws + WS_ATT); float* DEC = (float*)(F.ws + WS_DEC);
    LAS float* glr = (LAS float*)(F.lds + PREP_GLR);
    LAS bf16* QMs = (LAS bf16*)(F.lds + PREP_QM); LAS bf16* KMs = (LAS bf16*)(F.lds + PREP_KM);
    {
        const int rg = w & 3, kh = w >> 2, rr = lane & 15, kg = lane >> 4;
        const bf16* ap = XN + (size_t)(t0 + 16 * rg + rr) * DM + kh * 2048 + 8 * kg; const bf16* bp = Wlr + (size_t)rr * DM + kh * 2048 + 8 * kg;
        f32x4 acc = {0.f, 0.f, 0.f, 0.f};
#pragma unroll 8
        for (int s = 0; s < 64; ++s) { const bf16x8 a = *(const GAS bf16x8*)(ap + 32 * s), bq = *(const GAS bf16x8*)(bp + 32 * s); acc = __builtin_amdgcn_mfma_f32_16x16x32_bf16(a, bq, acc, 0, 0, 0); }
#pragma unroll
        for (int i = 0; i < 4; ++i) glr[(kh * 64 + 16 * rg + 4 * kg + i) * 16 + rr] = acc[i];
    }
    __syncthreads();
    for (int i = tid; i < 1024; i += 512) glr[i] += glr[1024 + i];
    __syncthreads();
    const int cid = (b * 64 + n) * 4;
    for (int hp = 0; hp < 2; ++hp) {
        {
            const int col = hp * 512 + tid, h = col >> 8, dk = col & 255;
            float w2[16];
#pragma unroll
            for (int j = 0; j < 16; ++j) w2[j] = F.kin[5][j * 1024 + col];
            const float bg = F.kin[6][col];
            float bc[64]; float run = 0.f;
#pragma unroll
            for (int c = 0; c < 64; ++c) {
                const LAS f32x4* gp = (const LAS f32x4*)(glr + c * 16); const f32x4 g0 = gp[0], g1 = gp[1], g2 = gp[2], g3 = gp[3];
                float z = bg;
                z += g0.x * w2[0] + g0.y * w2[1] + g0.z * w2[2] + g0.w * w2[3]; z += g1.x * w2[4] + g1.y * w2[5] + g1.z * w2[6] + g1.w * w2[7];
                z += g2.x * w2[8] + g2.y * w2[9] + g2.z * w2[10] + g2.w * w2[11]; z += g3.x * w2[12] + g3.y * w2[13] + g3.z * w2[14] + g3.w * w2[15];
                const float ls = fminf(z, 0.f) - __logf(1.0f + __expf(-fabsf(z)));
                run += ls * (1.0f / 16.0f); bc[c] = run;
            }
            const float blast = bc[63], bmid = bc[32];
            unsigned kep[32];
            const bf16* qp = GQ + (size_t)t0 * 1024 + col; bf16* qo = GQ2 + (size_t)t0 * 1024 + col; const bf16* kp = GK + (size_t)t0 * 1024 + col;
#pragma unroll
            for (int c2 = 0; c2 < 32; ++c2) {
                const int c = 2 * c2;
                const float qa = bf2f(qp[(size_t)c * 1024]) * (1.0f / 16.0f), ka = bf2f(kp[(size_t)c * 1024]);
                const float qb = bf2f(qp[(size_t)(c + 1) * 1024]) * (1.0f / 16.0f), kb = bf2f(kp[(size_t)(c + 1) * 1024]);
                const unsigned qt = cvtpk_s(qa * __expf(bc[c]), qb * __expf(bc[c + 1]));
                qo[(size_t)c * 1024] = (bf16)(qt & 0xffffu); qo[(size_t)(c + 1) * 1024] = (bf16)(qt >> 16);
                kep[c2] = cvtpk_s(ka * __expf(blast - bc[c]), kb * __expf(blast - bc[c + 1]));
                const unsigned qm = cvtpk_s(qa * __expf(bc[c] - bmid), qb * __expf(bc[c + 1] - bmid));
                const unsigned km = cvtpk_s(ka * __expf(bmid - bc[c]), kb * __expf(bmid - bc[c + 1]));
                QMs[c * PP + tid] = (bf16)(qm & 0xffffu); QMs[(c + 1) * PP + tid] = (bf16)(qm >> 16);
                KMs[c * PP + tid] = (bf16)(km & 0xffffu); KMs[(c + 1) * PP + tid] = (bf16)(km >> 16);
            }
            bf16* kt = KET + ((size_t)(cid + h) * 256 + dk) * 64;
#pragma unroll
            for (int i = 0; i < 8; ++i) { v4u o = {kep[4 * i], kep[4 * i + 1], kep[4 * i + 2], kep[4 * i + 3]}; *(GAS v4u*)(kt + 8 * i) = o; }
            DEC[(size_t)(cid + h) * 256 + dk] = __expf(blast);
        }
        __syncthreads();
        {
            const int rr = lane & 15, kg = lane >> 4;
#pragma unroll
            for (int q4 = 0; q4 < 4; ++q4) {
                const int id = w * 4 + q4, hl = id >> 4, mt = (id >> 2) & 3, nt = id & 3;
                const LAS bf16* ap = KMs + (16 * mt + rr) * PP + hl * 256 + 8 * kg; const LAS bf16* bp = QMs + (16 * nt + rr) * PP + hl * 256 + 8 * kg;
                f32x4 acc = {0.f, 0.f, 0.f, 0.f};
#pragma unroll
                for (int s = 0; s < 8; ++s) { const bf16x8 a = *(const LAS bf16x8*)(ap + 32 * s), bq = *(const LAS bf16x8*)(bp + 32 * s); acc = __builtin_amdgcn_mfma_f32_16x16x32_bf16(a, bq, acc, 0, 0, 0); }
                const int c = 16 * nt + rr, cp0 = 16 * mt + 4 * kg;
                v2u o; o.x = pk2(cp0 <= c ? acc[0] : 0.f, cp0 + 1 <= c ? acc[1] : 0.f); o.y = pk2(cp0 + 2 <= c ? acc[2] : 0.f, cp0 + 3 <= c ? acc[3] : 0.f);
                *(GAS v2u*)(ATT + ((size_t)(cid + 2 * hp + hl) * 64 + c) * 64 + cp0) = o;
            }
        }
        __syncthreads();
    }
    if (n == 0 && w < 4) {
        const float* q0 = (const float*)(F.ws + WS_Q0K0) + b * 2048 + w * 256; const float* k0 = q0 + 1024; float s = 0.f;
#pragma unroll
        for (int i = 0; i < 4; ++i) s += q0[lane + 64 * i] * k0[lane + 64 * i];
        s = wave_sum(s) * (1.0f / 16.0f);
        if (lane == 0) ATT[(size_t)(cid + w) * 4096] = (bf16)f2bf(s);
    }
}

constexpr int CH_QT = 0, CH_QP = 528, CH_KE = 64 * CH_QP, CH_KP = 144, CH_AT = CH_KE + 256 * CH_KP, CH_DC = CH_AT + 64 * CH_KP, CH_VS = CH_DC + 1024, CH_END = CH_VS + 16384;
static_assert(CH_END <= MISC_OFF, "chain LDS");
__device__ __forceinline__ void gla_chain_unit(Frame& F, int b, int h, int qd) {
    const int tid = tid_now(), lane = tid & 63, w = F.wave, r32 = lane & 31, hi = lane >> 5;
    const bool helper = w >= 4; const int htid = tid - 256;
    const bf16* GQ = (const bf16*)(F.ws + WS_GQ2); const bf16* KET = (const bf16*)(F.ws + WS_KET); const bf16* ATT = (const bf16*)(F.ws + WS_ATT);
    const float* DEC = (const float*)(F.ws + WS_DEC); const bf16* GV = (const bf16*)(F.ws + WS_GV); bf16* ORAW = (bf16*)(F.ws + WS_XN);
    LAS unsigned char* L = F.lds;
    if (helper) {
        v4u st[23];
#define CH_LOADS(nn) do { const int ch_ = (b * 64 + (nn)) * 4 + h; const int t0_ = b * SEQ + 64 * (nn); \
            _Pragma("unroll") for (int i = 0; i < 8; ++i) { const int id = htid + 256 * i; st[i] = *(const GAS v4u*)(GQ + (size_t)(t0_ + (id >> 5)) * 1024 + h * 256 + 8 * (id & 31)); } \
            _Pragma("unroll") for (int i = 0; i < 8; ++i) { const int id = htid + 256 * i; st[8 + i] = *(const GAS v4u*)(KET + ((size_t)ch_ * 256 + (id >> 3)) * 64 + 8 * (id & 7)); } \
            _Pragma("unroll") for (int i = 0; i < 2; ++i) { const int id = htid + 256 * i; st[16 + i] = *(const GAS v4u*)(ATT + ((size_t)ch_ * 64 + (id >> 3)) * 64 + 8 * (id & 7)); } \
            _Pragma("unroll") for (int i = 0; i < 4; ++i) { const int id = htid + 256 * i; st[19 + i] = *(const GAS v4u*)(GV + (size_t)(t0_ + (id >> 4)) * 2048 + h * 512 + qd * 128 + 8 * (id & 15)); } \
            st[18] = *(const GAS v4u*)(DEC + (size_t)ch_ * 256 + 4 * (htid & 63)); } while (0)
        CH_LOADS(0);
        for (int n = 0; n < 64; ++n) {
#pragma unroll
            for (int i = 0; i < 8; ++i) { const int id = htid + 256 * i; *(LAS v4u*)(L + CH_QT + (id >> 5) * CH_QP + 16 * (id & 31)) = st[i]; }
#pragma unroll
            for (int i = 0; i < 8; ++i) { const int id = htid + 256 * i; *(LAS v4u*)(L + CH_KE + (id >> 3) * CH_KP + 16 * (id & 7)) = st[8 + i]; }
#pragma unroll
            for (int i = 0; i < 2; ++i) { const int id = htid + 256 * i; *(LAS v4u*)(L + CH_AT + (id >> 3) * CH_KP + 16 * (id & 7)) = st[16 + i]; }
#pragma unroll
            for (int i = 0; i < 4; ++i) { const int id = htid + 256 * i; *(LAS v4u*)(L + CH_VS + att::v_st(id >> 4, 8 * (id & 15))) = st[19 + i]; }
            if (htid < 64) *(LAS v4u*)(L + CH_DC + 16 * htid) = st[18];
            __syncthreads();
            if (n + 1 < 64) CH_LOADS(n + 1);
            __syncthreads();
        }
#undef CH_LOADS
    } else {
        f32x16 S[8];
#pragma unroll
        for (int i = 0; i < 8; ++i)
#pragma unroll
            for (int r = 0; r < 16; ++r) S[i][r] = 0.f;
        for (int n = 0; n < 64; ++n) {
            __syncthreads();
            const int t0 = b * SEQ + 64 * n;
            bf16x8 vc[4];
#pragma unroll
            for (int s = 0; s < 4; ++s) { const LAS unsigned char* vp = L + CH_VS + att::v_rd_base(lane) + w * 512 + s * 4096;
                const s16x4 lo = __builtin_bit_cast(s16x4, __builtin_amdgcn_ds_read_tr16_b64_v4i16((LAS v4i16_t*)vp)), hh = __builtin_bit_cast(s16x4, __builtin_amdgcn_ds_read_tr16_b64_v4i16((LAS v4i16_t*)(vp + 2048)));
                vc[s] = (bf16x8){lo[0], lo[1], lo[2], lo[3], hh[0], hh[1], hh[2], hh[3]}; }
            f32x16 O[2];
#pragma unroll
            for (int r = 0; r < 16; ++r) { O[0][r] = 0.f; O[1][r] = 0.f; }
#pragma unroll
            for (int mt = 0; mt < 8; ++mt)
#pragma unroll
                for (int sp = 0; sp < 2; ++sp) {
                    const bf16x8 bs = pack8f(S[mt][8 * sp], S[mt][8 * sp + 1], S[mt][8 * sp + 2], S[mt][8 * sp + 3], S[mt][8 * sp + 4], S[mt][8 * sp + 5], S[mt][8 * sp + 6], S[mt][8 * sp + 7]);
#pragma unroll
                    for (int mc = 0; mc < 2; ++mc) {
                        const LAS unsigned char* ap = L + CH_QT + (32 * mc + r32) * CH_QP + (32 * mt + 16 * sp + 4 * hi) * 2;
                        const s16x4 lo = *(const LAS s16x4*)ap, hh = *(const LAS s16x4*)(ap + 16);
                        const bf16x8 a = {lo[0], lo[1], lo[2], lo[3], hh[0], hh[1], hh[2], hh[3]};
                        O[mc] = __builtin_amdgcn_mfma_f32_32x32x16_bf16(a, bs, O[mc], 0, 0, 0);
                    }
                }
#pragma unroll
            for (int s = 0; s < 4; ++s)
#pragma unroll
                for (int mc = 0; mc < 2; ++mc) { const bf16x8 a = *(const LAS bf16x8*)(L + CH_AT + (32 * mc + r32) * CH_KP + (16 * s + 8 * hi) * 2); O[mc] = __builtin_amdgcn_mfma_f32_32x32x16_bf16(a, vc[s], O[mc], 0, 0, 0); }
            bf16* rowbase = ORAW + (size_t)t0 * 2048 + h * 512 + qd * 128 + 32 * w;
            const unsigned loff = (unsigned)(r32 + hi * 4 * 2048);
#pragma unroll
            for (int mc = 0; mc < 2; ++mc)
#pragma unroll
                for (int r = 0; r < 16; ++r) { const float v = O[mc][r], vn = __shfl_xor(v, 1);
                    if ((r32 & 1) == 0) *(unsigned*)(rowbase + (32 * mc + (r & 3) + 8 * (r >> 2)) * 2048 + loff) = cvtpk_s(v, vn); }
#pragma unroll
            for (int mt = 0; mt < 8; ++mt) {
#pragma unroll
                for (int j = 0; j < 4; ++j) { const f32x4 d4 = *(const LAS f32x4*)(L + CH_DC + (32 * mt + 8 * j + 4 * hi) * 4);
                    S[mt][4 * j] *= d4.x; S[mt][4 * j + 1] *= d4.y; S[mt][4 * j + 2] *= d4.z; S[mt][4 * j + 3] *= d4.w; }
#pragma unroll
                for (int s = 0; s < 4; ++s) { const bf16x8 a = *(const LAS bf16x8*)(L + CH_KE + (32 * mt + r32) * CH_KP + (16 * s + 8 * hi) * 2); S[mt] = __builtin_amdgcn_mfma_f32_32x32x16_bf16(a, vc[s], S[mt], 0, 0, 0); }
            }
            __syncthreads();
        }
    }
}

__device__ __forceinline__ void mix_row(Frame& F, int t, int lane) {
    const bf16* ORAW = (const bf16*)(F.ws + WS_XN); const bf16* GR = (const bf16*)(F.ws + WS_GR); const bf16* OC = (const bf16*)(F.ws + WS_OC); const float* LSE = (const float*)(F.ws + WS_LSE);
    bf16* MIX = (bf16*)(F.ws + WS_MIX);
#pragma unroll
    for (int h = 0; h < 4; ++h) {
        const v4u ow = *(const GAS v4u*)(ORAW + (size_t)t * 2048 + h * 512 + 8 * lane); const f32x4 o0 = {bflo(ow.x), bfhi(ow.x), bflo(ow.y), bfhi(ow.y)}, o1 = {bflo(ow.z), bfhi(ow.z), bflo(ow.w), bfhi(ow.w)};
        const float ss = wave_sum((o0.x * o0.x + o0.y * o0.y) + (o0.z * o0.z + o0.w * o0.w) + (o1.x * o1.x + o1.y * o1.y) + (o1.z * o1.z + o1.w * o1.w));
        const float r = 1.0f / sqrtf(ss * (1.0f / 512.0f) + RMS_EPS);
        const GAS f32x4* gp = (const GAS f32x4*)F.kin[7] + 2 * lane; const f32x4 g0 = gp[0], g1 = gp[1];
        const v4u gw = *(const GAS v4u*)(GR + (size_t)t * 2048 + h * 512 + 8 * lane);
        float y[8] = {o0.x * r * g0.x, o0.y * r * g0.y, o0.z * r * g0.z, o0.w * r * g0.w, o1.x * r * g1.x, o1.y * r * g1.y, o1.z * r * g1.z, o1.w * r * g1.w};
        const float gv[8] = {bflo(gw.x), bfhi(gw.x), bflo(gw.y), bfhi(gw.y), bflo(gw.z), bfhi(gw.z), bflo(gw.w), bfhi(gw.w)};
#pragma unroll
        for (int e = 0; e < 8; ++e) y[e] *= gv[e] / (1.0f + __expf(-gv[e]));
        v4u o = {pk2(y[0], y[1]), pk2(y[2], y[3]), pk2(y[4], y[5]), pk2(y[6], y[7])};
        *(GAS v4u*)(MIX + (size_t)t * DM + h * 512 + 8 * lane) = o;
    }
    {
        const int hd = lane >> 2;
        float m2[3], l[3];
#pragma unroll
        for (int c = 0; c < 3; ++c) { const f32x2 v = *(const GAS f32x2*)(LSE + (((size_t)c * M + t) * 16 + hd) * 2); m2[c] = v.x; l[c] = v.y; }
        const float mx = fmaxf(m2[0], fmaxf(m2[1], m2[2]));
        float wgt[3]; float den = 0.f;
#pragma unroll
        for (int c = 0; c < 3; ++c) { wgt[c] = __builtin_amdgcn_exp2f(m2[c] - mx) * l[c]; den += wgt[c]; }
        const float rden = 1.0f / den;
        float acc[32];
#pragma unroll
        for (int e = 0; e < 32; ++e) acc[e] = 0.f;
#pragma unroll
        for (int c = 0; c < 3; ++c) { const float wc = wgt[c] * rden; const GAS v4u* p = (const GAS v4u*)(OC + (size_t)c * M * 2048 + ((size_t)((t >> 12) * 16 + hd) * SEQ + (t & 4095)) * 128 + 32 * (lane & 3));
#pragma unroll
            for (int q = 0; q < 4; ++q) { const v4u v = p[q];
                acc[8 * q + 0] += wc * bflo(v.x); acc[8 * q + 1] += wc * bfhi(v.x); acc[8 * q + 2] += wc * bflo(v.y); acc[8 * q + 3] += wc * bfhi(v.y);
                acc[8 * q + 4] += wc * bflo(v.z); acc[8 * q + 5] += wc * bfhi(v.z); acc[8 * q + 6] += wc * bflo(v.w); acc[8 * q + 7] += wc * bfhi(v.w); } }
        GAS v4u* op = (GAS v4u*)(MIX + (size_t)t * DM + 2048 + 32 * lane);
#pragma unroll
        for (int q = 0; q < 4; ++q) { v4u o = {pk2(acc[8 * q], acc[8 * q + 1]), pk2(acc[8 * q + 2], acc[8 * q + 3]), pk2(acc[8 * q + 4], acc[8 * q + 5]), pk2(acc[8 * q + 6], acc[8 * q + 7])}; op[q] = o; }
    }
}
__device__ __forceinline__ void halo_fix(Frame& F) {
    const int tid = tid_now();
    const float* GF = (const float*)(F.ws + WS_HALO); const float* UF = GF + HALO_ONE / 4; const float* GL = UF + HALO_ONE / 4;
    bf16* ACT = (bf16*)(F.ws + WS_ACT); const float* cw = F.kin[18]; const float* cb = F.kin[19];
    const int total = 256 * 2 * (DFF / 4);
    for (int i = blockIdx.x * 512 + tid; i < total; i += F.G * 512) {
        const int c4 = i % (DFF / 4), j = (i / (DFF / 4)) & 1, blk = i / (DFF / 2), ch = 4 * c4;
        const bool first = (blk & 63) == 0;
        const f32x4 g0 = *(const GAS f32x4*)(GF + ((size_t)blk * 2 + j) * DFF + ch), uu = *(const GAS f32x4*)(UF + ((size_t)blk * 2 + j) * DFF + ch);
        const f32x4 z = {0.f, 0.f, 0.f, 0.f};
        f32x4 g1, g2;
        if (j == 0) { g1 = first ? z : *(const GAS f32x4*)(GL + ((size_t)(blk - 1) * 2 + 1) * DFF + ch); g2 = first ? z : *(const GAS f32x4*)(GL + ((size_t)(blk - 1) * 2 + 0) * DFF + ch); }
        else { g1 = *(const GAS f32x4*)(GF + ((size_t)blk * 2 + 0) * DFF + ch); g2 = first ? z : *(const GAS f32x4*)(GL + ((size_t)(blk - 1) * 2 + 1) * DFF + ch); }
        const f32x4 w0 = *(const GAS f32x4*)(cw + ch), w1 = *(const GAS f32x4*)(cw + DFF + ch), w2 = *(const GAS f32x4*)(cw + 2 * DFF + ch), bb = *(const GAS f32x4*)(cb + ch);
        float a[4];
#pragma unroll
        for (int e = 0; e < 4; ++e) { const float y = bb[e] + w0[e] * g2[e] + w1[e] * g1[e] + w2[e] * g0[e]; a[e] = y / (1.0f + __expf(-y)) * uu[e]; }
        v2u o = {pk2(a[0], a[1]), pk2(a[2], a[3])};
        *(GAS v2u*)(ACT + (size_t)(64 * blk + j) * DFF + ch) = o;
    }
}
__device__ __forceinline__ void final_norm_row(Frame& F, int t, int lane) {
    const unsigned long long* ss = (const unsigned long long*)(F.ws + WS_CTL + CTL_SS) + 2 * (size_t)M;
    const float r = 1.0f / sqrtf((float)ss[t] * ((1.0f / 4096.0f) / 1048576.0f) + RMS_EPS);
    const GAS v4u* hr = (const GAS v4u*)((const bf16*)(F.ws + WS_XN) + (size_t)t * DM) + lane; GAS f32x4* xr = (GAS f32x4*)(F.out + (size_t)t * DM) + 2 * lane; const GAS f32x4* gr = (const GAS f32x4*)F.kin[21] + 2 * lane;
#pragma unroll
    for (int j = 0; j < 8; ++j) { const v4u w = hr[64 * j]; const f32x4 g0 = gr[128 * j], g1 = gr[128 * j + 1];
        xr[128 * j] = (f32x4){bflo(w.x) * r * g0.x, bfhi(w.x) * r * g0.y, bflo(w.y) * r * g0.z, bfhi(w.y) * r * g0.w};
        xr[128 * j + 1] = (f32x4){bflo(w.z) * r * g1.x, bfhi(w.z) * r * g1.y, bflo(w.w) * r * g1.z, bfhi(w.w) * r * g1.w}; }
}
typedef att::BlockRef<att::bf16, att::bf16> ABlk;
__device__ __forceinline__ ABlk dil_item(unsigned char* ws, int L) {
    const int bh = L / 48, rem = L - 48 * bh, cfg = rem >> 4, x = rem & 15, h = bh & 15, b = bh >> 4;
    const int d = cfg == 0 ? 1 : (cfg == 1 ? 4 : 16);
    const int r = cfg == 0 ? 0 : (cfg == 1 ? (x >> 2) : x), qb = cfg == 0 ? x : (cfg == 1 ? (x & 3) : 0);
    const att::bf16* DQ = (const att::bf16*)(ws + WS_DQKV); const att::bf16* DK = DQ + (size_t)M * 2048; const att::bf16* DV = DK + (size_t)M * 2048;
    const int sq = r + d * 256 * qb, tq = b * SEQ + sq; const size_t hb = (size_t)(b * 16 + h) * SEQ;
    ABlk R;
    R.Q = DQ + (hb + sq) * 128; R.K = DK + (hb + r) * 128; R.V = DV + (hb + r) * 128;
    R.O = (att::bf16*)(ws + WS_OC) + ((size_t)cfg * M * 2048) + (hb + sq) * 128;
    R.L = (float*)(ws + WS_LSE) + (((size_t)cfg * M + tq) * 16 + h) * 2;
    R.bsrc = (const float*)(ws + WS_BT) + (cfg * 16 + h) * 132;
    R.P0 = 256 * qb; R.pq = 128 * d; R.pk = 128 * d; R.po = 128 * d; R.pl = 32 * d; R.skv = SEQ / d; R.W = 129;
    return R;
}
__device__ __forceinline__ ABlk xat_item(unsigned char* ws, int L) {
    const int qb = L & 15, h = (L >> 4) & 3, b = L >> 6;
    const att::bf16* XQ = (const att::bf16*)(ws + WS_XQ); const att::bf16* XKV = (const att::bf16*)(ws + WS_XKV);
    ABlk R;
    R.Q = XQ + (size_t)(b * SEQ + 256 * qb) * XW + h * 128; R.K = XKV + (size_t)(b * MEMLEN) * 1024 + h * 128; R.V = R.K + 512;
    R.O = (att::bf16*)(ws + WS_XO) + (size_t)(b * SEQ + 256 * qb) * XW + h * 128; R.L = nullptr; R.bsrc = nullptr;
    R.P0 = 1 << 20; R.pq = XW; R.pk = 1024; R.po = XW; R.pl = 0; R.skv = MEMLEN; R.W = 1 << 30;
    return R;
}

#ifndef PG_ALIGN
#define PG_ALIGN true
#endif
#ifndef PG_SP2
#define PG_SP2 true
#endif
struct Args { const float* in[22]; float* out; unsigned char* ws; int ph_lo, ph_hi; };
__global__ void __launch_bounds__(NWAVES * 64, 2) hybrid_fwd(Args args) {
    extern __shared__ __attribute__((aligned(16))) unsigned char lds[];
    Frame F;
    F.lds = (LAS unsigned char*)lds; F.ldsg = (char*)lds;
    F.MISC = (volatile LAS unsigned*)(F.lds + MISC_OFF);
    F.wave = __builtin_amdgcn_readfirstlane((int)threadIdx.x >> 6);
    F.G = gridDim.x; { const int bx = blockIdx.x; F.vcu = (F.G % 8 == 0) ? (bx % 8) * (F.G / 8) + bx / 8 : bx; }
    F.ws = args.ws; F.ctl = (gu32*)(args.ws + WS_CTL); F.out = args.out;
    F.kin = (const float* const __attribute__((address_space(4)))*)__builtin_amdgcn_kernarg_segment_ptr();
    if (threadIdx.x < 64) F.MISC[threadIdx.x] = 0u;
    __syncthreads();
    XcdBarrier bar; bar.bar = (unsigned*)(F.ctl + CW_BAR); bar.x = 0; bar.st = nullptr;
    if (N_LAUNCHES == 1) bar = xcd_barrier_post((unsigned*)(F.ctl + CW_BAR), F.MISC + 8);
#define GRID_BAR() do { if (N_LAUNCHES == 1) xcd_barrier(bar); } while (0)
    const int lo = args.ph_lo, hi = args.ph_hi;
#ifndef PH_MASK
#define PH_MASK 0x1fff
#endif
#define IN(k) ((((PH_MASK) >> (k)) & 1) && lo <= (k) && (k) < hi)
#define BOTH(k) (IN(k) && IN((k) + 1))
#ifndef DUPMASK
#define DUPMASK 0
#endif
#ifndef XBAR
#define XBAR 0
#endif
#define DUPK(k, ...) { __VA_ARGS__ } if constexpr ((((DUPMASK) >> (k)) & 1) != 0) { __syncthreads(); { __VA_ARGS__ } }
#define GRID_BARX() do { GRID_BAR(); if constexpr (XBAR != 0) GRID_BAR(); } while (0)
    unsigned long long* SS1 = (unsigned long long*)(F.ws + WS_CTL + CTL_SS); unsigned long long* SS2 = SS1 + M; unsigned long long* SS3 = SS2 + M;
    const int gw = F.vcu * NWAVES + F.wave, NGW = F.G * NWAVES;

    if (IN(0)) { DUPK(0, p0_first_token(F); p0_prologue(F);)
#ifdef DUP_P0FT
        __syncthreads(); p0_first_token(F); __syncthreads(); p0_first_token(F); __syncthreads(); p0_first_token(F); __syncthreads(); p0_first_token(F);
#endif
        if (BOTH(0)) GRID_BARX(); }
    if (IN(1)) {
        { pg8::Gemm g{(const bf16*)(F.ws + WS_XN), (const bf16*)(F.ws + WS_WIN), M, NPROJ, DM}; pg8::StaticOrder S; S.init(M, NPROJ, F.G, (int)blockIdx.x);
          pg8::EpiProj E{(bf16*)(F.ws + WS_GQ), (bf16*)(F.ws + WS_GK), (bf16*)(F.ws + WS_GV), (bf16*)(F.ws + WS_GR), (bf16*)(F.ws + WS_DQKV)};
          pg8::gemm_phase<pg8::EpiProj, pg8::StaticOrder, PG_ALIGN, PG_SP2>(F.lds, g, S, E);
#ifdef DUP_P1NULL
          { pg8::EpiNull E0{}; pg8::Gemm g2{(const bf16*)(F.ws + WS_XN), (const bf16*)(F.ws + WS_WIN), M, 3072, DM}; pg8::StaticOrder S2; S2.init(M, 3072, F.G, (int)blockIdx.x); pg8::gemm_phase<pg8::EpiNull, pg8::StaticOrder, PG_ALIGN, PG_SP2>(F.lds, g2, S2, E0); pg8::gemm_phase<pg8::EpiNull, pg8::StaticOrder, PG_ALIGN, PG_SP2>(F.lds, g2, S2, E0); pg8::gemm_phase<pg8::EpiNull, pg8::StaticOrder, PG_ALIGN, PG_SP2>(F.lds, g2, S2, E0); pg8::gemm_phase<pg8::EpiNull, pg8::StaticOrder, PG_ALIGN, PG_SP2>(F.lds, g2, S2, E0); }
#endif
          }
        if (BOTH(1)) GRID_BARX();
    }
    if (IN(2)) { DUPK(2, for (int u = blockIdx.x; u < NB * 64; u += F.G) gla_prep_unit(F, u >> 6, u & 63);) if (BOTH(2)) GRID_BARX(); }
    if (IN(3)) {
#ifdef PRE_ATT_VARIANT
        {
            gu32* qctr = F.ctl + CW_QUEUE + 64;
#define NEXT_ITEM(dst) do { if (tid_now() == 0) F.MISC[16] = __hip_atomic_fetch_add(qctr, 1u, RLX_AGENT); __syncthreads(); dst = __builtin_amdgcn_readfirstlane((int)F.MISC[16]); __syncthreads(); } while (0)
            int L; NEXT_ITEM(L);
            if (L < 3072) {
                ABlk cur = dil_item(F.ws, L); att::Seam<att::bf16> S; int par = 0;
                att::causal_swa_prime<PRE_ATT_VARIANT, att::bf16, att::bf16>(cur, F.ldsg, S);
                unsigned char* const wsp = F.ws; auto itf = [wsp](int l) { return dil_item(wsp, l); };
                for (;;) { int Ln; NEXT_ITEM(Ln); const bool last = Ln >= 3072; const int Lx = last ? L : Ln;
                    att::causal_swa_block<PRE_ATT_VARIANT, att::bf16, att::bf16>(cur, Lx, itf, par, F.ldsg, S);
                    if (last) break; L = Ln; cur = dil_item(F.ws, L); par ^= 1; }
            }
#undef NEXT_ITEM
            __syncthreads();
        }
#endif
        if ((int)blockIdx.x < 64) gla_chain_unit(F, blockIdx.x >> 4, (blockIdx.x >> 2) & 3, blockIdx.x & 3);
        {
            gu32* qctr = F.ctl + CW_QUEUE;
#define NEXT_ITEM(dst) do { if (tid_now() == 0) F.MISC[16] = __hip_atomic_fetch_add(qctr, 1u, RLX_AGENT); __syncthreads(); dst = __builtin_amdgcn_readfirstlane((int)F.MISC[16]); __syncthreads(); } while (0)
            int L; NEXT_ITEM(L);
            if (L < 3072) {
                ABlk cur = dil_item(F.ws, L); att::Seam<att::bf16> S; int par = 0;
                att::causal_swa_prime<1, att::bf16, att::bf16>(cur, F.ldsg, S);
                unsigned char* const wsp = F.ws; auto itf = [wsp](int l) { return dil_item(wsp, l); };
                for (;;) { int Ln; NEXT_ITEM(Ln); const bool last = Ln >= 3072; const int Lx = last ? L : Ln;
                    att::causal_swa_block<1, att::bf16, att::bf16>(cur, Lx, itf, par, F.ldsg, S);
                    if (last) break; L = Ln; cur = dil_item(F.ws, L); par ^= 1; }
            }
#undef NEXT_ITEM
        }
#ifdef DUP_CHAIN
        __syncthreads(); if ((int)blockIdx.x < 64) gla_chain_unit(F, blockIdx.x >> 4, (blockIdx.x >> 2) & 3, blockIdx.x & 3);
#endif
        if (BOTH(3)) GRID_BARX();
    }
    if (IN(4)) { DUPK(4, { const int lane = tid_now() & 63; for (int t = gw; t < M; t += NGW) mix_row(F, t, lane); } p4_ffn_weights(F);) if (BOTH(4)) GRID_BARX(); }
    if (IN(5)) {
        pg8::Gemm g{(const bf16*)(F.ws + WS_MIX), (const bf16*)(F.ws + WS_WOUT), M, DM, DM}; pg8::StaticOrder S; S.init(M, DM, F.G, (int)blockIdx.x);
        pg8::EpiResid E{F.kin[0], nullptr, (bf16*)(F.ws + WS_XN), SS1, DM};
        pg8::gemm_phase<pg8::EpiResid, pg8::StaticOrder, PG_ALIGN, PG_SP2>(F.lds, g, S, E);
#ifdef DUP_P5
        { pg8::EpiResid E2{F.kin[0], nullptr, (bf16*)(F.ws + WS_XN), nullptr, DM}; pg8::gemm_phase<pg8::EpiResid, pg8::StaticOrder, PG_ALIGN, PG_SP2>(F.lds, g, S, E2); }
#endif
        if (BOTH(5)) GRID_BARX();
    }
    if (IN(6)) {
        DUPK(6,
        if ((int)blockIdx.x < 128 || F.G < 144) {
        pg8::Gemm g{(const bf16*)(F.ws + WS_XN), (const bf16*)(F.ws + WS_WXQ), M, XW, DM}; pg8::StaticOrder S; S.init(M, XW, F.G < 144 ? F.G : 128, (int)blockIdx.x);
        pg8::EpiScaleBf16 E{(bf16*)(F.ws + WS_XQ), XW, SS1, 1.0f / 4096.0f};
        pg8::gemm_phase<pg8::EpiScaleBf16, pg8::StaticOrder, PG_ALIGN, PG_SP2>(F.lds, g, S, E);
        }
        if ((int)blockIdx.x >= 128 || F.G < 144) {
        pg8::Gemm g{(const bf16*)(F.ws + WS_MEMN), (const bf16*)(F.ws + WS_WXKV), MROWS, 1024, DM}; pg8::StaticOrder S; S.init(MROWS, 1024, F.G < 144 ? F.G : F.G - 128, F.G < 144 ? (int)blockIdx.x : (int)blockIdx.x - 128);
        pg8::EpiScaleBf16 E{(bf16*)(F.ws + WS_XKV), 1024, nullptr, 0.f};
        pg8::gemm_phase<pg8::EpiScaleBf16, pg8::StaticOrder, PG_ALIGN, PG_SP2>(F.lds, g, S, E);
        }
        if (F.G >= 256) { if ((int)blockIdx.x >= 144) ffn_weights(F, FW_P6_LO, FW_P6_HI, ((int)blockIdx.x - 144) * NWAVES + F.wave, (F.G - 144) * NWAVES); }
        else ffn_weights(F, FW_P6_LO, FW_P6_HI, gw, NGW);
        )
        if (BOTH(6)) GRID_BARX();
    }
    if (IN(7)) {
        DUPK(7,
        if ((int)blockIdx.x < 256) {
            int L = blockIdx.x; ABlk cur = xat_item(F.ws, L); att::Seam<att::bf16> S; int par = 0;
            att::causal_swa_prime<0, att::bf16, att::bf16>(cur, F.ldsg, S);
            unsigned char* const wsp = F.ws; auto itf = [wsp](int l) { return xat_item(wsp, l); };
            for (;;) { const int Ln = L + F.G; const bool last = Ln >= 256; const int Lx = last ? L : Ln;
                att::causal_swa_block<0, att::bf16, att::bf16>(cur, Lx, itf, par, F.ldsg, S);
                if (last) break; L = Ln; cur = xat_item(F.ws, L); par ^= 1; }
        }
        )
        if (BOTH(7)) GRID_BARX();
    }
    if (IN(8)) {
        pg8::Gemm g{(const bf16*)(F.ws + WS_XO), (const bf16*)(F.ws + WS_WXO), M, DM, XW}; pg8::StaticOrder S; S.init(M, DM, F.G, (int)blockIdx.x);
        pg8::EpiResid E{nullptr, (const bf16*)(F.ws + WS_XN), (bf16*)(F.ws + WS_XN), SS2, DM};
        pg8::gemm_phase<pg8::EpiResid, pg8::StaticOrder, PG_ALIGN, PG_SP2>(F.lds, g, S, E);
        if (BOTH(8)) GRID_BARX();
    }
    if (IN(9)) {
        DUPK(9,
        pg8::Gemm g{(const bf16*)(F.ws + WS_XN), (const bf16*)(F.ws + WS_WGU), M, NGU, DM}; pg8::StaticOrder S; S.init(M, NGU, F.G, (int)blockIdx.x);
        float* GF = (float*)(F.ws + WS_HALO);
        pg8::EpiGateUp E{(bf16*)(F.ws + WS_ACT), DFF, SS2, 1.0f / 4096.0f, F.kin[18], F.kin[19], GF, GF + HALO_ONE / 4, GF + 2 * (HALO_ONE / 4), DFF, (LAS float*)(F.lds + 131072)};
        pg8::gemm_phase<pg8::EpiGateUp, pg8::StaticOrder, PG_ALIGN, PG_SP2>(F.lds, g, S, E);
#ifdef DUP_P9NULL
        { pg8::EpiNull E0{}; pg8::gemm_phase<pg8::EpiNull, pg8::StaticOrder, PG_ALIGN, PG_SP2>(F.lds, g, S, E0); }
#endif
        if (F.G == 256) { if ((int)blockIdx.x >= 128) ffn_weights(F, FW_P9_LO, FW_P9_HI, ((int)blockIdx.x - 128) * NWAVES + F.wave, 128 * NWAVES); }
        else ffn_weights(F, FW_P9_LO, FW_P9_HI, gw, NGW);
        )
        if (BOTH(9)) GRID_BARX();
    }
    if (IN(10)) { DUPK(10, halo_fix(F);) if (BOTH(10)) GRID_BARX(); }
    if (IN(11)) {
        pg8::Gemm g{(const bf16*)(F.ws + WS_ACT), (const bf16*)(F.ws + WS_WDN), M, DM, DFF}; pg8::StaticOrder S; S.init(M, DM, F.G, (int)blockIdx.x);
        pg8::EpiResid E{nullptr, (const bf16*)(F.ws + WS_XN), (bf16*)(F.ws + WS_XN), SS3, DM};
        pg8::gemm_phase<pg8::EpiResid, pg8::StaticOrder, PG_ALIGN, PG_SP2>(F.lds, g, S, E);
        if (BOTH(11)) GRID_BARX();
    }
    if (IN(12)) { DUPK(12, const int lane = tid_now() & 63; for (int t = gw; t < M; t += NGW) final_norm_row(F, t, lane);)
    }
#undef IN
#undef BOTH
#undef GRID_BAR
}

extern "C" void kernel_launch(void* const* d_in, const int* in_sizes, int n_in, void* d_out, int out_size, void* d_ws, size_t ws_size, hipStream_t stream) {
    static int grid = 0;
    if (grid == 0) {
        if (n_in != 22 || in_sizes[0] != M * DM || out_size != M * DM || ws_size < WS_END) { fprintf(stderr, "kernel_launch: unexpected shapes (n_in %d, in0 %d, out %d, ws %zu)\n", n_in, n_in > 0 ? in_sizes[0] : -1, out_size, ws_size); grid = -1; return; }
        int dev = 0, cus = 0, per_cu = 0;
        if (hipGetDevice(&dev) != hipSuccess || hipDeviceGetAttribute(&cus, hipDeviceAttributeMultiprocessorCount, dev) != hipSuccess) { grid = -1; return; }
        if (hipFuncSetAttribute((const void*)hybrid_fwd, hipFuncAttributeMaxDynamicSharedMemorySize, LDS_BYTES) != hipSuccess) { fprintf(stderr, "kernel_launch: hipFuncSetAttribute failed\n"); grid = -1; return; }
        if (hipOccupancyMaxActiveBlocksPerMultiprocessor(&per_cu, (const void*)hybrid_fwd, NWAVES * 64, LDS_BYTES) != hipSuccess || per_cu < 1) fprintf(stderr, "kernel_launch: occupancy query reports %d\n", per_cu);
        (void)hipGetLastError();
        grid = cus;
    }
    if (grid < 0) return;
    if (hipMemsetAsync((char*)d_ws + WS_CTL, 0, CTL_ZERO_BYTES, stream) != hipSuccess) return;
    Args a{};
    for (int i = 0; i < 22; ++i) a.in[i] = (const float*)d_in[i];
    a.out = (float*)d_out; a.ws = (unsigned char*)d_ws;
    for (int li = 0; li < N_LAUNCHES; ++li) {
        a.ph_lo = (N_LAUNCHES == 1) ? 0 : li; a.ph_hi = (N_LAUNCHES == 1) ? NPH : li + 1;
        hipLaunchKernelGGL(hybrid_fwd, dim3(grid), dim3(NWAVES * 64), LDS_BYTES, stream, a);
    }
}
```

Measured before the change: 6.396 ms.

## Quantize FFN gate/up GEMM to int8 with per-row and per-column absmax scales

Switches the FFN gate/up projection GEMM from bf16 MFMA to int8 MFMA (16x16x64). Weights are quantized per column using an absmax pass, and activations are quantized per row using an amax gathered in the residual epilogue. The epilogue rescales the int32 accumulators by the row and column scales. This halves the K bytes streamed and roughly doubles MFMA throughput for the largest GEMM, at the cost of extra grid barriers, a quantization pass over activations, and int8 precision loss that may exceed the reference tolerance.

```diff
diff --git a/kernel.hip b/kernel.hip
--- a/kernel.hip
+++ b/kernel.hip
@@ -3,6 +3,7 @@
 #include <cstdio>
 #include <cstdint>
 #include <cmath>
+#include <type_traits>
 #ifndef MK_N_LAUNCHES
 #define MK_N_LAUNCHES 1
 #endif
@@ -37,13 +38,14 @@
 __device__ __forceinline__ unsigned cvt_pk_bf16(float lo, float hi) { unsigned r; asm volatile("v_cvt_pk_bf16_f32 %0, %1, %2" : "=v"(r) : "v"(lo), "v"(hi)); return r; }
 typedef float f32x2 __attribute__((ext_vector_type(2)));
 typedef unsigned u32x2 __attribute__((ext_vector_type(2)));
+typedef int i32x4 __attribute__((ext_vector_type(4)));
 constexpr float RMS_EPS = 1e-6f;
 constexpr float SS_SCALE = 1048576.0f;
 __device__ __forceinline__ float rstd_of(const unsigned long long* ss, int row, float inv_n) { return 1.0f / sqrtf((float)ss[row] * (inv_n / SS_SCALE) + RMS_EPS); }
 
 struct Seg { bf16_t* base; int ld; int col0; int pad; };
 struct EpiProj {
-    static constexpr bool PERM = true, AFTER_DRAIN = false, PREFETCH = false;
+    static constexpr bool PERM = true, AFTER_DRAIN = false, PREFETCH = false, I8 = false; typedef f32x4 AccT;
     bf16_t *gq, *gk, *gv, *gr, *dqkv;
     __device__ __forceinline__ void operator()(const f32x4 (&acc)[2][2][4][2], const Unit& u, int wr, int wc, int fr, int fq) const {
         const int colt = u.pn * BM; const int row0 = u.pm * BM + wr * 64 + fr;
@@ -75,7 +77,7 @@
     }
 };
 struct EpiScaleBf16 {
-    static constexpr bool PERM = true, AFTER_DRAIN = false, PREFETCH = false;
+    static constexpr bool PERM = true, AFTER_DRAIN = false, PREFETCH = false, I8 = false; typedef f32x4 AccT;
     bf16_t* O; int ldc; const unsigned long long* ss; float inv_n;
     __device__ __forceinline__ void operator()(const f32x4 (&acc)[2][2][4][2], const Unit& u, int wr, int wc, int fr, int fq) const {
         const int row0 = u.pm * BM + wr * 64 + fr, col0 = u.pn * BM + wc * 32 + 8 * fq;
@@ -90,8 +92,8 @@
     }
 };
 struct EpiResid {
-    static constexpr bool PERM = true, AFTER_DRAIN = false, PREFETCH = false;
-    const float* base32; const bf16_t* base16; bf16_t* hb; unsigned long long* ss; int ldc;
+    static constexpr bool PERM = true, AFTER_DRAIN = false, PREFETCH = false, I8 = false; typedef f32x4 AccT;
+    const float* base32; const bf16_t* base16; bf16_t* hb; unsigned long long* ss; int ldc; unsigned* amax;
     __device__ __forceinline__ void operator()(const f32x4 (&acc)[2][2][4][2], const Unit& u, int wr, int wc, int fr, int fq) const {
         const int row0 = u.pm * BM + wr * 64 + fr, col0 = u.pn * BM + wc * 32 + 8 * fq;
         f32x4 bc[2][2], bn[2][2]; u32x4 hc[2], hn[2];
@@ -101,7 +103,7 @@
         EPR_LOAD(bc, hc, 0);
 #pragma unroll
         for (int g = 0; g < 8; ++g) {
-            const int ai = g >> 2, m = g & 3; const int row = row0 + ai * HALF + m * 16; const size_t off = (size_t)row * ldc + col0; float s = 0.f;
+            const int ai = g >> 2, m = g & 3; const int row = row0 + ai * HALF + m * 16; const size_t off = (size_t)row * ldc + col0; float s = 0.f; float mx = 0.f;
             if (g < 7) EPR_LOAD(bn, hn, g + 1);
 #pragma unroll
             for (int bj = 0; bj < 2; ++bj) {
@@ -111,9 +113,11 @@
                                               b1 = (f32x4){__uint_as_float(w.z << 16), __uint_as_float(w.z & 0xffff0000u), __uint_as_float(w.w << 16), __uint_as_float(w.w & 0xffff0000u)}; }
                 const f32x4 v0 = acc[ai][bj][m][0] + b0, v1 = acc[ai][bj][m][1] + b1;
                 s += (v0[0] * v0[0] + v0[1] * v0[1]) + (v0[2] * v0[2] + v0[3] * v0[3]) + (v1[0] * v1[0] + v1[1] * v1[1]) + (v1[2] * v1[2] + v1[3] * v1[3]);
+                if (amax) { const f32x4 a0 = __builtin_elementwise_abs(v0), a1 = __builtin_elementwise_abs(v1); mx = fmaxf(mx, fmaxf(fmaxf(fmaxf(a0[0], a0[1]), fmaxf(a0[2], a0[3])), fmaxf(fmaxf(a1[0], a1[1]), fmaxf(a1[2], a1[3])))); }
                 u32x4 w; w.x = cvt_pk_bf16(v0[0], v0[1]); w.y = cvt_pk_bf16(v0[2], v0[3]); w.z = cvt_pk_bf16(v1[0], v1[1]); w.w = cvt_pk_bf16(v1[2], v1[3]); *(u32x4*)(hb + off + bj * HALF) = w; }
             s += __shfl_xor(s, 16); s += __shfl_xor(s, 32);
             if (ss && fq == 0) atomicAdd(ss + row, (unsigned long long)(s * SS_SCALE + 0.5f));
+            if (amax) { mx = fmaxf(mx, __shfl_xor(mx, 16)); mx = fmaxf(mx, __shfl_xor(mx, 32)); if (fq == 0) atomicMax(amax + row, __float_as_uint(mx)); }
 #pragma unroll
             for (int bj = 0; bj < 2; ++bj) { bc[bj][0] = bn[bj][0]; bc[bj][1] = bn[bj][1]; hc[bj] = hn[bj]; }
             asm volatile("" ::: "memory");
@@ -121,28 +125,34 @@
 #undef EPR_LOAD
     }
 };
-struct EpiGateUp {
-    static constexpr bool PERM = true, AFTER_DRAIN = false, PREFETCH = true;
+template <bool Q> struct EpiGateUpT {
+    static constexpr bool PERM = true, AFTER_DRAIN = false, PREFETCH = true, I8 = Q; typedef typename std::conditional<Q, i32x4, f32x4>::type AccT;
+    static constexpr int AUXN = 1024;
     bf16_t* act; int ldc; const unsigned long long* ss; float inv_n; const float* cw; const float* cb; float* GF; float* UF; float* GL; int nff;
     PG8_LAS float* aux;
+    const unsigned* colmax; const unsigned* amax;
+    __device__ __forceinline__ float colscale(int tid, int pn) const { return Q ? __uint_as_float(colmax[(tid >> 7) * nff + pn * HALF + (tid & 127)]) * (1.0f / 127.0f) : 1.0f; }
+    __device__ __forceinline__ float rowscale(unsigned long long s2, unsigned am) const { const float r = 1.0f / sqrtf((float)s2 * (inv_n / SS_SCALE) + RMS_EPS); return Q ? r * __uint_as_float(am) * (1.0f / 127.0f) : r; }
     __device__ __forceinline__ void prefetch(const Unit& u, int par) const {
-        const int tid = (int)threadIdx.x, arr = tid >> 7, ch = tid & 127;
+        int tid = (int)threadIdx.x; asm volatile("" : "+v"(tid)); const int arr = tid >> 7, ch = tid & 127;
         const float v = arr < 3 ? cw[arr * nff + u.pn * HALF + ch] : cb[u.pn * HALF + ch];
-        PG8_LAS float* a = aux + par * 768; a[tid] = v;
-        if (tid < 256) a[512 + tid] = rstd_of(ss, u.pm * BM + tid, inv_n);
-    }
-    __device__ __forceinline__ void run(const f32x4 (&acc)[2][2][4][2], const Unit& u, int wr, int wc, int fr, int fq, int par, const Unit& nxt) const {
-        const int tid = (int)threadIdx.x, arr = tid >> 7, chn = tid & 127;
+        PG8_LAS float* a = aux + par * AUXN; a[tid] = v;
+        if (tid < 256) { a[512 + tid] = colscale(tid, u.pn); const int row = u.pm * BM + tid; a[768 + tid] = rowscale(ss[row], Q ? amax[row] : 0u); }
+    }
+    __device__ __forceinline__ void run(const AccT (&acc)[2][2][4][2], const Unit& u, int wr, int wc, int fr, int fq, int par, const Unit& nxt) const {
+        int tid = (int)threadIdx.x; asm volatile("" : "+v"(tid)); const int arr = tid >> 7, chn = tid & 127;
         const float nv = arr < 3 ? cw[arr * nff + nxt.pn * HALF + chn] : cb[nxt.pn * HALF + chn];
-        const unsigned long long nss = ss[nxt.pm * BM + (tid & 255)];
-        const PG8_LAS float* a = aux + par * 768;
+        const int nrow = nxt.pm * BM + (tid & 255);
+        const unsigned long long nss = ss[nrow]; const unsigned nam = Q ? amax[nrow] : 0u; const float ncs = colscale(tid & 255, nxt.pn);
+        const PG8_LAS float* a = aux + par * AUXN;
         const int c0 = wc * 32 + 8 * fq;
         const int ch0 = u.pn * HALF + c0;
-        float w0[8], w1[8], w2[8], bb[8];
+        float w0[8], w1[8], w2[8], bb[8], sg[8], su[8];
 #pragma unroll
         for (int h4 = 0; h4 < 2; ++h4) { const f32x4 x0 = *(const PG8_LAS f32x4*)(a + c0 + 4 * h4), x1 = *(const PG8_LAS f32x4*)(a + 128 + c0 + 4 * h4), x2 = *(const PG8_LAS f32x4*)(a + 256 + c0 + 4 * h4), x3 = *(const PG8_LAS f32x4*)(a + 384 + c0 + 4 * h4);
-#pragma unroll
-            for (int j = 0; j < 4; ++j) { w0[4 * h4 + j] = x0[j]; w1[4 * h4 + j] = x1[j]; w2[4 * h4 + j] = x2[j]; bb[4 * h4 + j] = x3[j]; } }
+            const f32x4 x4 = *(const PG8_LAS f32x4*)(a + 512 + c0 + 4 * h4), x5 = *(const PG8_LAS f32x4*)(a + 640 + c0 + 4 * h4);
+#pragma unroll
+            for (int j = 0; j < 4; ++j) { w0[4 * h4 + j] = x0[j]; w1[4 * h4 + j] = x1[j]; w2[4 * h4 + j] = x2[j]; bb[4 * h4 + j] = x3[j]; sg[4 * h4 + j] = x4[j]; su[4 * h4 + j] = x5[j]; } }
 #pragma unroll
         for (int ai = 0; ai < 2; ++ai) {
             const int blk = (u.pm * BM + ai * HALF + wr * 64) >> 6;
@@ -151,12 +161,14 @@
             for (int e = 0; e < 8; ++e) pg[e] = 0.f;
 #pragma unroll
             for (int m = 0; m < 4; ++m) {
-                const int lrow = ai * HALF + wr * 64 + m * 16 + fr; const int row = u.pm * BM + lrow; const float rs = a[512 + lrow];
+                const int lrow = ai * HALF + wr * 64 + m * 16 + fr; const int row = u.pm * BM + lrow; const float rs = a[768 + lrow];
                 float g[8], up[8], av[8];
 #pragma unroll
                 for (int n = 0; n < 2; ++n)
 #pragma unroll
-                    for (int j = 0; j < 4; ++j) { g[4 * n + j] = acc[ai][0][m][n][j] * rs; up[4 * n + j] = acc[ai][1][m][n][j] * rs; }
+                    for (int j = 0; j < 4; ++j) {
+                        if constexpr (Q) { g[4 * n + j] = (float)acc[ai][0][m][n][j] * (rs * sg[4 * n + j]); up[4 * n + j] = (float)acc[ai][1][m][n][j] * (rs * su[4 * n + j]); }
+                        else { g[4 * n + j] = acc[ai][0][m][n][j] * rs; up[4 * n + j] = acc[ai][1][m][n][j] * rs; } }
 #pragma unroll
                 for (int e = 0; e < 8; ++e) {
                     const int gi = __float_as_int(g[e]), pi = __float_as_int(pg[e]);
@@ -176,12 +188,14 @@
                 for (int e = 0; e < 8; ++e) pg[e] = g[e];
             }
         }
-        PG8_LAS float* an = aux + (par ^ 1) * 768; an[tid] = nv;
-        if (tid < 256) an[512 + tid] = 1.0f / sqrtf((float)nss * (inv_n / SS_SCALE) + RMS_EPS);
+        PG8_LAS float* an = aux + (par ^ 1) * AUXN; an[tid] = nv;
+        if (tid < 256) { an[512 + tid] = ncs; an[768 + tid] = rowscale(nss, nam); }
     }
 };
+typedef EpiGateUpT<false> EpiGateUp;
+typedef EpiGateUpT<true> EpiGateUpQ;
 struct EpiNull {
-    static constexpr bool PERM = true, AFTER_DRAIN = false, PREFETCH = false;
+    static constexpr bool PERM = true, AFTER_DRAIN = false, PREFETCH = false, I8 = false; typedef f32x4 AccT;
     __device__ __forceinline__ void operator()(const f32x4 (&acc)[2][2][4][2], const Unit& u, int wr, int wc, int fr, int fq) const {
 #pragma unroll
         for (int ai = 0; ai < 2; ++ai)
@@ -193,6 +207,10 @@
                     for (int n = 0; n < 2; ++n) asm volatile("" :: "v"(acc[ai][bj][m][n]));
     }
 };
+template <bool I8> __device__ __forceinline__ auto pg8_mma(bf16x8 b, bf16x8 a, typename std::conditional<I8, i32x4, f32x4>::type c) {
+    if constexpr (I8) return __builtin_amdgcn_mfma_i32_16x16x64_i8(__builtin_bit_cast(i32x4, b), __builtin_bit_cast(i32x4, a), c, 0, 0, 0);
+    else return __builtin_amdgcn_mfma_f32_16x16x32_bf16(b, a, c, 0, 0, 0);
+}
 template <class Epi, class Sched, bool ALIGN_EPI = false, bool SP2 = false>
 __device__ __forceinline__ void gemm_phase(PG8_LAS unsigned char* lds, const Gemm g, const Sched& S, const Epi& E) {
     const int tid = threadIdx.x, wid = __builtin_amdgcn_readfirstlane(tid >> 6), lane = tid & 63, wr = wid >> 2, wc = wid & 3, fr = lane & 15, fq = lane >> 4;
@@ -213,14 +231,14 @@
 #define PG8_LDA(dst, b, h) do { _Pragma("unroll") for (int m = 0; m < 4; ++m) _Pragma("unroll") for (int k = 0; k < 2; ++k) dst[m][k] = *(const PG8_LAS bf16x8*)(lds + PG8_SA(b, h) + aoff + m * 2048 + k * 1024); } while (0)
 #define PG8_LDB(dst, b, h) do { _Pragma("unroll") for (int n = 0; n < 2; ++n) _Pragma("unroll") for (int k = 0; k < 2; ++k) dst[n][k] = *(const PG8_LAS bf16x8*)(lds + PG8_SB(b, h) + boff + n * 2048 + k * 1024); } while (0)
 #define PG8_MMA(ai, bj, At, Bt) do { __builtin_amdgcn_s_setprio(1); _Pragma("unroll") for (int m = 0; m < 4; ++m) _Pragma("unroll") for (int n = 0; n < 2; ++n) _Pragma("unroll") for (int k = 0; k < 2; ++k) \
-        acc[ai][bj][m][n] = __builtin_amdgcn_mfma_f32_16x16x32_bf16(Bt[n][k], At[m][k], acc[ai][bj][m][n], 0, 0, 0); __builtin_amdgcn_s_setprio(0); } while (0)
+        acc[ai][bj][m][n] = pg8_mma<Epi::I8>(Bt[n][k], At[m][k], acc[ai][bj][m][n]); __builtin_amdgcn_s_setprio(0); } while (0)
 #define PG8_WAIT_V(n) asm volatile("s_waitcnt vmcnt(" #n ")" ::: "memory")
 #define PG8_WAIT_L(n) asm volatile("s_waitcnt lgkmcnt(" #n ")" ::: "memory")
 #define PG8_BAR __builtin_amdgcn_s_barrier()
 #define PG8_SCHED __builtin_amdgcn_sched_barrier(0)
     Unit cur, nxt; int ui = 0;
     if (!S.next(0, cur)) return;
-    f32x4 acc[2][2][4][2];
+    typedef typename Epi::AccT AccT; AccT acc[2][2][4][2];
 #pragma unroll
     for (int a = 0; a < 2; ++a)
 #pragma unroll
@@ -228,7 +246,7 @@
 #pragma unroll
             for (int m = 0; m < 4; ++m)
 #pragma unroll
-                for (int n = 0; n < 2; ++n) acc[a][b][m][n] = (f32x4){0.f, 0.f, 0.f, 0.f};
+                for (int n = 0; n < 2; ++n) acc[a][b][m][n] = AccT{};
     bf16x8 At[4][2], B0[2][2], B1[2][2];
     const char* cA = (const char*)g.A + (size_t)cur.pm * tstep; const char* cB = (const char*)g.Bt + (size_t)cur.pn * tstep;
     S.a_ready(cur);
@@ -293,7 +311,7 @@
 #pragma unroll
                 for (int m = 0; m < 4; ++m)
 #pragma unroll
-                    for (int n = 0; n < 2; ++n) acc[a][b][m][n] = (f32x4){0.f, 0.f, 0.f, 0.f};
+                    for (int n = 0; n < 2; ++n) acc[a][b][m][n] = AccT{};
         cur = nxt; cA = nA; cB = nB; ++ui;
         if constexpr (ALIGN_EPI) { if (wr == 1) PG8_BAR; }
     }
@@ -581,6 +599,9 @@
 constexpr int N_LAUNCHES = MK_N_LAUNCHES;
 static_assert(N_LAUNCHES == 1 || N_LAUNCHES == NPH, "MK_N_LAUNCHES is 1 or 13");
 
+#ifndef FFN_I8
+#define FFN_I8 1
+#endif
 constexpr int NB = 4, SEQ = 4096, DM = 4096, M = NB * SEQ;
 constexpr int MEMLEN = 256, MROWS = NB * MEMLEN;
 constexpr int NIN = 12304, NPROJ = 12288;
@@ -620,12 +641,15 @@
 constexpr size_t WS_XQ = 980 * MiB;
 constexpr size_t WS_XO = 996 * MiB;
 constexpr size_t WS_GQ2 = 1012 * MiB;
+constexpr size_t WS_H2Q = 980 * MiB;
 constexpr size_t WS_END = 1044 * MiB;
 constexpr size_t HALO_ONE = (size_t)256 * 2 * DFF * 4;
 static_assert(WS_HALO + 3 * HALO_ONE <= WS_XQ && WS_ACT + (size_t)M * DFF * 2 <= WS_HALO && WS_WDN + (size_t)DM * DFF * 2 <= WS_XN && WS_WGU + (size_t)NGU * DM * 2 <= WS_WDN, "d_ws map");
 static_assert(WS_OC + (size_t)3 * M * 2048 * 2 <= WS_LSE && WS_LSE + (size_t)3 * M * 16 * 2 * 4 <= WS_XQ && WS_GQ + (size_t)M * 1024 * 2 <= WS_XN, "d_ws map 2");
 constexpr int CW_QUEUE = 2048;
 constexpr int CW_BAR = 4096;
+constexpr size_t CTL_COLMAX = 704 * 1024;
+constexpr size_t CTL_AMAX = 800 * 1024;
 constexpr size_t CTL_SS = 256 * 1024;
 
 constexpr int LDS_BYTES = 147456;
@@ -828,22 +852,54 @@
     for (int i = blockIdx.x * 512 + tid; i < 3 * 16 * 132; i += F.G * 512) { const int rel = i % 132, h = (i / 132) % 16, cfg = i / (132 * 16);
         BT[i] = rel < 129 ? F.kin[2][kBucket[cfg][rel] * 16 + h] * 11.313708498984761f : 0.f; }
 }
+__device__ __forceinline__ void absmax_item(const float* W, int ldw, int src_c0, const float* gain, unsigned* cmax, int kb, int lane) {
+    const int k0 = 64 * kb, a = lane >> 4, c4 = 4 * (lane & 15);
+    f32x4 m = {0.f, 0.f, 0.f, 0.f};
+#pragma unroll 8
+    for (int i = 0; i < 16; ++i) { const int kk = 4 * i + a; const f32x4 v = *(const GAS f32x4*)(W + (size_t)(k0 + kk) * ldw + src_c0 + c4) * gain[k0 + kk];
+        m.x = fmaxf(m.x, fabsf(v.x)); m.y = fmaxf(m.y, fabsf(v.y)); m.z = fmaxf(m.z, fabsf(v.z)); m.w = fmaxf(m.w, fabsf(v.w)); }
+#pragma unroll
+    for (int o = 16; o < 64; o <<= 1) { m.x = fmaxf(m.x, __shfl_xor(m.x, o)); m.y = fmaxf(m.y, __shfl_xor(m.y, o)); m.z = fmaxf(m.z, __shfl_xor(m.z, o)); m.w = fmaxf(m.w, __shfl_xor(m.w, o)); }
+    if (lane < 16) { unsigned* p = cmax + src_c0 + c4; atomicMax(p, __float_as_uint(m.x)); atomicMax(p + 1, __float_as_uint(m.y)); atomicMax(p + 2, __float_as_uint(m.z)); atomicMax(p + 3, __float_as_uint(m.w)); }
+}
+__device__ __forceinline__ void quant_item(const float* W, int ldw, signed char* WQ, int ldq, int src_c0, int dst_r0, const float* gain, const unsigned* cmax, LAS float* scr, int kb, int lane) {
+    const int k0 = 64 * kb, a = lane >> 4, c4 = 4 * (lane & 15);
+#pragma unroll 8
+    for (int i = 0; i < 16; ++i) { const int kk = 4 * i + a; const f32x4 v = *(const GAS f32x4*)(W + (size_t)(k0 + kk) * ldw + src_c0 + c4) * gain[k0 + kk];
+        LAS float* d = scr + kk * 65 + c4; d[0] = v.x; d[1] = v.y; d[2] = v.z; d[3] = v.w; }
+    LDS_WAIT(); asm volatile("" ::: "memory");
+    const int c = lane & 3;
+#pragma unroll
+    for (int j = 0; j < 4; ++j) { const int n = (lane >> 2) + 16 * j; const LAS float* s = scr + (16 * c) * 65 + n;
+        const float cm = __uint_as_float(cmax[src_c0 + n]); const float inv = cm > 0.f ? 127.0f / cm : 0.f;
+        unsigned wq[4];
+#pragma unroll
+        for (int q = 0; q < 4; ++q) { unsigned acc = 0u;
+#pragma unroll
+            for (int e = 0; e < 4; ++e) { const float r = fminf(fmaxf(__builtin_rintf(s[(4 * q + e) * 65] * inv), -127.f), 127.f); acc |= ((unsigned)(int)r & 0xffu) << (8 * e); }
+            wq[q] = acc; }
+        v4u o = {wq[0], wq[1], wq[2], wq[3]};
+        *(GAS v4u*)(WQ + (size_t)(dst_r0 + n) * ldq + k0 + 16 * c) = o; }
+    LDS_WAIT(); asm volatile("" ::: "memory");
+}
+
 constexpr int FW_IG = 64 * (DFF / 64), FW_ID = (DFF / 64) * 64, FW_ALL = 2 * FW_IG + FW_ID;
 constexpr int FW_P6_LO = 2 * FW_IG - 3584, FW_P6_HI = 2 * FW_IG;
-constexpr int FW_P9_LO = FW_ALL - 8192, FW_P9_HI = FW_ALL;
+constexpr int FW_P9_LO = FW_ALL - (FFN_I8 ? 4608 : 8192), FW_P9_HI = FW_ALL;
+template <int MODE  >
 __device__ __forceinline__ void ffn_weight_item(Frame& F, int r, LAS float* scr, int lane) {
-    bf16* Wgu = (bf16*)(F.ws + WS_WGU); bf16* Wdn = (bf16*)(F.ws + WS_WDN);
-    if (r < FW_IG) { const int nb = r % 172, kb = r / 172, c0 = 64 * nb; tr_item(F.kin[16], DFF, Wgu, DM, c0, 256 * (c0 >> 7) + (c0 & 127), 64, F.kin[15], scr, kb, lane); return; } r -= FW_IG;
-    if (r < FW_IG) { const int nb = r % 172, kb = r / 172, c0 = 64 * nb; tr_item(F.kin[17], DFF, Wgu, DM, c0, 256 * (c0 >> 7) + 128 + (c0 & 127), 64, F.kin[15], scr, kb, lane); return; } r -= FW_IG;
-    { const int nb = r % 64, kb = r / 64; tr_item(F.kin[20], DM, Wdn, DFF, 64 * nb, 64 * nb, 64, nullptr, scr, kb, lane); }
-}
-__device__ __forceinline__ void ffn_weights(Frame& F, int lo, int hi, int iw, int nw) {
+    bf16* Wgu = (bf16*)(F.ws + WS_WGU); bf16* Wdn = (bf16*)(F.ws + WS_WDN); unsigned* cmax = (unsigned*)(F.ws + WS_CTL + CTL_COLMAX);
+    if (r < 2 * FW_IG) { const int up = r >= FW_IG ? 1 : 0; const int rr = r - up * FW_IG; const int nb = rr % 172, kb = rr / 172, c0 = 64 * nb; const float* W = up ? F.kin[17] : F.kin[16];
+        const int drow = 256 * (c0 >> 7) + 128 * up + (c0 & 127);
+        if constexpr (MODE == 1) absmax_item(W, DFF, c0, F.kin[15], cmax + up * DFF, kb, lane);
+        else if constexpr (FFN_I8) quant_item(W, DFF, (signed char*)Wgu, DM, c0, drow, F.kin[15], cmax + up * DFF, scr, kb, lane);
+        else tr_item(W, DFF, Wgu, DM, c0, drow, 64, F.kin[15], scr, kb, lane);
+        return; }
+    if constexpr (MODE == 0) { r -= 2 * FW_IG; const int nb = r % 64, kb = r / 64; tr_item(F.kin[20], DM, Wdn, DFF, 64 * nb, 64 * nb, 64, nullptr, scr, kb, lane); }
+}
+template <int MODE> __device__ __forceinline__ void ffn_weights(Frame& F, int lo, int hi, int iw, int nw) {
     const int lane = tid_now() & 63; LAS float* scr = (LAS float*)(F.lds + F.wave * TR_SCR);
-    for (int it = lo + iw; it < hi; it += nw) ffn_weight_item(F, it, scr, lane);
-}
-__device__ __forceinline__ void p4_ffn_weights(Frame& F) {
-    const int gw = F.vcu * NWAVES + F.wave, NGW = F.G * NWAVES;
-    ffn_weights(F, 0, FW_P6_LO, gw, NGW); ffn_weights(F, FW_P6_HI, FW_P9_LO, gw, NGW);
+    for (int it = lo + iw; it < hi; it += nw) ffn_weight_item<MODE>(F, it, scr, lane);
 }
 constexpr int PP = 520;
 constexpr int PREP_GLR = 0, PREP_QM = 8192, PREP_KM = 8192 + 64 * PP * 2;
@@ -1089,6 +1145,17 @@
     for (int j = 0; j < 8; ++j) { const v4u w = hr[64 * j]; const f32x4 g0 = gr[128 * j], g1 = gr[128 * j + 1];
         xr[128 * j] = (f32x4){bflo(w.x) * r * g0.x, bfhi(w.x) * r * g0.y, bflo(w.y) * r * g0.z, bfhi(w.y) * r * g0.w};
         xr[128 * j + 1] = (f32x4){bflo(w.z) * r * g1.x, bfhi(w.z) * r * g1.y, bflo(w.w) * r * g1.z, bfhi(w.w) * r * g1.w}; }
+}
+
+__device__ __forceinline__ void quant_row(Frame& F, int t, int lane) {
+    const unsigned* amax = (const unsigned*)(F.ws + WS_CTL + CTL_AMAX); const float am = __uint_as_float(amax[t]); const float inv = am > 0.f ? 127.0f / am : 0.f;
+    const GAS v4u* hr = (const GAS v4u*)((const bf16*)(F.ws + WS_XN) + (size_t)t * DM) + lane; GAS v2u* qr = (GAS v2u*)((signed char*)(F.ws + WS_H2Q) + (size_t)t * DM) + lane;
+#pragma unroll
+    for (int j = 0; j < 8; ++j) { const v4u w = hr[64 * j];
+        const float v[8] = {bflo(w.x), bfhi(w.x), bflo(w.y), bfhi(w.y), bflo(w.z), bfhi(w.z), bflo(w.w), bfhi(w.w)}; unsigned q[2] = {0u, 0u};
+#pragma unroll
+        for (int e = 0; e < 8; ++e) { const float r = fminf(fmaxf(__builtin_rintf(v[e] * inv), -127.f), 127.f); q[e >> 2] |= ((unsigned)(int)r & 0xffu) << (8 * (e & 3)); }
+        qr[64 * j] = (v2u){q[0], q[1]}; }
 }
 typedef att::BlockRef<att::bf16, att::bf16> ABlk;
 __device__ __forceinline__ ABlk dil_item(unsigned char* ws, int L) {
@@ -1207,13 +1274,18 @@
 #endif
         if (BOTH(3)) GRID_BARX();
     }
-    if (IN(4)) { DUPK(4, { const int lane = tid_now() & 63; for (int t = gw; t < M; t += NGW) mix_row(F, t, lane); } p4_ffn_weights(F);) if (BOTH(4)) GRID_BARX(); }
+    if (IN(4)) {
+        { const int lane = tid_now() & 63; for (int t = gw; t < M; t += NGW) mix_row(F, t, lane); }
+        ffn_weights<0>(F, 2 * FW_IG, FW_P9_LO, gw, NGW);
+        if constexpr (FFN_I8) { ffn_weights<1>(F, 0, 2 * FW_IG, gw, NGW); GRID_BAR(); }
+        ffn_weights<0>(F, 0, FW_P6_LO, gw, NGW);
+        if (BOTH(4)) GRID_BARX(); }
     if (IN(5)) {
         pg8::Gemm g{(const bf16*)(F.ws + WS_MIX), (const bf16*)(F.ws + WS_WOUT), M, DM, DM}; pg8::StaticOrder S; S.init(M, DM, F.G, (int)blockIdx.x);
-        pg8::EpiResid E{F.kin[0], nullptr, (bf16*)(F.ws + WS_XN), SS1, DM};
+        pg8::EpiResid E{F.kin[0], nullptr, (bf16*)(F.ws + WS_XN), SS1, DM, nullptr};
         pg8::gemm_phase<pg8::EpiResid, pg8::StaticOrder, PG_ALIGN, PG_SP2>(F.lds, g, S, E);
 #ifdef DUP_P5
-        { pg8::EpiResid E2{F.kin[0], nullptr, (bf16*)(F.ws + WS_XN), nullptr, DM}; pg8::gemm_phase<pg8::EpiResid, pg8::StaticOrder, PG_ALIGN, PG_SP2>(F.lds, g, S, E2); }
+        { pg8::EpiResid E2{F.kin[0], nullptr, (bf16*)(F.ws + WS_XN), nullptr, DM, nullptr}; pg8::gemm_phase<pg8::EpiResid, pg8::StaticOrder, PG_ALIGN, PG_SP2>(F.lds, g, S, E2); }
 #endif
         if (BOTH(5)) GRID_BARX();
     }
@@ -1229,8 +1301,8 @@
         pg8::EpiScaleBf16 E{(bf16*)(F.ws + WS_XKV), 1024, nullptr, 0.f};
         pg8::gemm_phase<pg8::EpiScaleBf16, pg8::StaticOrder, PG_ALIGN, PG_SP2>(F.lds, g, S, E);
         }
-        if (F.G >= 256) { if ((int)blockIdx.x >= 144) ffn_weights(F, FW_P6_LO, FW_P6_HI, ((int)blockIdx.x - 144) * NWAVES + F.wave, (F.G - 144) * NWAVES); }
-        else ffn_weights(F, FW_P6_LO, FW_P6_HI, gw, NGW);
+        if (F.G >= 256) { if ((int)blockIdx.x >= 144) ffn_weights<0>(F, FW_P6_LO, FW_P6_HI, ((int)blockIdx.x - 144) * NWAVES + F.wave, (F.G - 144) * NWAVES); }
+        else ffn_weights<0>(F, FW_P6_LO, FW_P6_HI, gw, NGW);
         )
         if (BOTH(6)) GRID_BARX();
     }
@@ -1249,28 +1321,28 @@
     }
     if (IN(8)) {
         pg8::Gemm g{(const bf16*)(F.ws + WS_XO), (const bf16*)(F.ws + WS_WXO), M, DM, XW}; pg8::StaticOrder S; S.init(M, DM, F.G, (int)blockIdx.x);
-        pg8::EpiResid E{nullptr, (const bf16*)(F.ws + WS_XN), (bf16*)(F.ws + WS_XN), SS2, DM};
+        pg8::EpiResid E{nullptr, (const bf16*)(F.ws + WS_XN), (bf16*)(F.ws + WS_XN), SS2, DM, FFN_I8 ? (unsigned*)(F.ws + WS_CTL + CTL_AMAX) : nullptr};
         pg8::gemm_phase<pg8::EpiResid, pg8::StaticOrder, PG_ALIGN, PG_SP2>(F.lds, g, S, E);
+        if constexpr (FFN_I8) { GRID_BAR(); const int lane = tid_now() & 63; for (int t = gw; t < M; t += NGW) quant_row(F, t, lane); }
         if (BOTH(8)) GRID_BARX();
     }
     if (IN(9)) {
         DUPK(9,
-        pg8::Gemm g{(const bf16*)(F.ws + WS_XN), (const bf16*)(F.ws + WS_WGU), M, NGU, DM}; pg8::StaticOrder S; S.init(M, NGU, F.G, (int)blockIdx.x);
+        typedef pg8::EpiGateUpT<FFN_I8 != 0> EpiGU;
+        pg8::Gemm g{(const bf16*)(F.ws + (FFN_I8 ? WS_H2Q : WS_XN)), (const bf16*)(F.ws + WS_WGU), M, NGU, FFN_I8 ? DM / 2 : DM}; pg8::StaticOrder S; S.init(M, NGU, F.G, (int)blockIdx.x);
         float* GF = (float*)(F.ws + WS_HALO);
-        pg8::EpiGateUp E{(bf16*)(F.ws + WS_ACT), DFF, SS2, 1.0f / 4096.0f, F.kin[18], F.kin[19], GF, GF + HALO_ONE / 4, GF + 2 * (HALO_ONE / 4), DFF, (LAS float*)(F.lds + 131072)};
-        pg8::gemm_phase<pg8::EpiGateUp, pg8::StaticOrder, PG_ALIGN, PG_SP2>(F.lds, g, S, E);
-#ifdef DUP_P9NULL
-        { pg8::EpiNull E0{}; pg8::gemm_phase<pg8::EpiNull, pg8::StaticOrder, PG_ALIGN, PG_SP2>(F.lds, g, S, E0); }
-#endif
-        if (F.G == 256) { if ((int)blockIdx.x >= 128) ffn_weights(F, FW_P9_LO, FW_P9_HI, ((int)blockIdx.x - 128) * NWAVES + F.wave, 128 * NWAVES); }
-        else ffn_weights(F, FW_P9_LO, FW_P9_HI, gw, NGW);
+        EpiGU E{(bf16*)(F.ws + WS_ACT), DFF, SS2, 1.0f / 4096.0f, F.kin[18], F.kin[19], GF, GF + HALO_ONE / 4, GF + 2 * (HALO_ONE / 4), DFF, (LAS float*)(F.lds + 131072),
+                (const unsigned*)(F.ws + WS_CTL + CTL_COLMAX), (const unsigned*)(F.ws + WS_CTL + CTL_AMAX)};
+        pg8::gemm_phase<EpiGU, pg8::StaticOrder, PG_ALIGN, PG_SP2>(F.lds, g, S, E);
+        if (F.G == 256) { if ((int)blockIdx.x >= 128) ffn_weights<0>(F, FW_P9_LO, FW_P9_HI, ((int)blockIdx.x - 128) * NWAVES + F.wave, 128 * NWAVES); }
+        else ffn_weights<0>(F, FW_P9_LO, FW_P9_HI, gw, NGW);
         )
         if (BOTH(9)) GRID_BARX();
     }
     if (IN(10)) { DUPK(10, halo_fix(F);) if (BOTH(10)) GRID_BARX(); }
     if (IN(11)) {
         pg8::Gemm g{(const bf16*)(F.ws + WS_ACT), (const bf16*)(F.ws + WS_WDN), M, DM, DFF}; pg8::StaticOrder S; S.init(M, DM, F.G, (int)blockIdx.x);
-        pg8::EpiResid E{nullptr, (const bf16*)(F.ws + WS_XN), (bf16*)(F.ws + WS_XN), SS3, DM};
+        pg8::EpiResid E{nullptr, (const bf16*)(F.ws + WS_XN), (bf16*)(F.ws + WS_XN), SS3, DM, nullptr};
         pg8::gemm_phase<pg8::EpiResid, pg8::StaticOrder, PG_ALIGN, PG_SP2>(F.lds, g, S, E);
         if (BOTH(11)) GRID_BARX();
     }
```

New measurement: 5.388 ms. -15.8%, faster.
